# Performance work log

Hardware: AMD Instinct MI355X
Metric: run time of the kernel (lower is better)

Reference implementation:

```python
"""One inference step (DEPTH layers) of a conditioned hybrid decoder: a PoolFormer-style
multi-scale causal pooling mixer and DSA-style indexer-selected sparse GQA attention (NoPE)
run in parallel on the same adaLN-modulated RMSNorm input, merged by per-channel sigmoid
gates, followed by an adaLN-modulated SwiGLU FFN and a final RMSNorm.

Inputs:
  x_prompt (BATCH, SEQ, D_MODEL), x_sample (DEC_BATCH, DEC_SEQ, D_MODEL)
  cache_k, cache_v (DEPTH, N_PHYS, PAGE_SIZE, N_KV_HEADS, HEAD_DIM)   paged
  cache_idx_k (DEPTH, N_PHYS, PAGE_SIZE, IDX_DIM)                      paged
  state_pool (DEPTH, DEC_BATCH, POOL_BUF, POOL_WIDTH)                  last 15 pooling-input rows
  page_table (DEC_BATCH, PAST_LEN // PAGE_SIZE) int32
  c_prompt (BATCH, D_MODEL), c_sample (DEC_BATCH, D_MODEL), then per-layer weights (leading DEPTH axis)
Returns tuple:
  y_prompt (BATCH, SEQ, D_MODEL), y_sample (DEC_BATCH, DEC_SEQ, D_MODEL),
  k_prompt, v_prompt (DEPTH, BATCH, SEQ, N_KV_HEADS, HEAD_DIM), idxk_prompt (DEPTH, BATCH, SEQ, IDX_DIM),
  pool_prompt (DEPTH, BATCH, POOL_BUF, POOL_WIDTH),
  k_sample, v_sample (DEPTH, DEC_BATCH, DEC_SEQ, N_KV_HEADS, HEAD_DIM), idxk_sample (DEPTH, DEC_BATCH, DEC_SEQ, IDX_DIM),
  pool_sample (DEPTH, DEC_BATCH, POOL_BUF, POOL_WIDTH)
"""
import jax, jax.numpy as jnp
from jax import lax

D_MODEL = 2048
BATCH = 2
SEQ = 4096
DEPTH = 1
DEC_BATCH = 128
DEC_SEQ = 4
PAST_LEN = 2048
PAGE_SIZE = 128

POOL_WINDOWS = (2, 4, 8, 16)
N_POOL_GROUPS = 4
POOL_WIDTH = D_MODEL // 2
POOL_GROUP = POOL_WIDTH // N_POOL_GROUPS
POOL_BUF = max(POOL_WINDOWS) - 1
HEAD_DIM = 128
N_HEADS = D_MODEL // HEAD_DIM
N_KV_HEADS = 4
N_GROUP = N_HEADS // N_KV_HEADS
ATTN_WIDTH = N_HEADS * HEAD_DIM
KV_WIDTH = N_KV_HEADS * HEAD_DIM
N_IDX_HEADS = 16
IDX_DIM = 64
TOPK_MAX = 256
Q_BLOCK = 128
D_FF = -(-8 * D_MODEL // (3 * 256)) * 256
RMS_EPS = 1e-6
IN_SIZES = (POOL_WIDTH, ATTN_WIDTH, KV_WIDTH, KV_WIDTH, N_IDX_HEADS * IDX_DIM, IDX_DIM, N_IDX_HEADS, D_MODEL, D_MODEL)
IN_WIDTH = sum(IN_SIZES)


def rmsnorm(x, g):
    xf = x.astype(jnp.float32)
    y = xf * lax.rsqrt(jnp.mean(xf * xf, axis=-1, keepdims=True) + RMS_EPS)
    return (y * g.astype(jnp.float32)).astype(x.dtype)


def modulate(x, g, shift, scale):
    return rmsnorm(x, g) * (1 + scale[:, None]) + shift[:, None]


def adaln(c, w_ada, b_ada):
    mod = jax.nn.silu(c) @ w_ada + b_ada
    return jnp.split(mod, 6, axis=-1)


def split_proj(p):
    outs, o = [], 0
    for s in IN_SIZES:
        outs.append(p[..., o:o + s])
        o += s
    return outs


def pool_mix(seq, start_pos, n_out, w_grp, scale):
    N, R, _ = seq.shape
    cs = jnp.cumsum(jnp.pad(seq.astype(jnp.float32), ((0, 0), (1, 0), (0, 0))), axis=1)
    out_idx = jnp.arange(R - n_out, R)
    pos = start_pos + out_idx
    cur = seq[:, R - n_out:].astype(jnp.float32)
    outs = []
    for g, w in enumerate(POOL_WINDOWS):
        sl = slice(g * POOL_GROUP, (g + 1) * POOL_GROUP)
        cs_g = cs[..., sl]
        lo = jnp.maximum(out_idx + 1 - w, 0)
        win_sum = cs_g[:, out_idx + 1] - cs_g[:, lo]
        cnt = jnp.minimum(pos + 1, w).astype(jnp.float32)
        outs.append(win_sum / cnt[None, :, None] - cur[..., sl])
    d = jnp.stack(outs, axis=2).astype(seq.dtype)
    y = jnp.einsum('ntgc,gce->ntge', d, w_grp).reshape(N, n_out, POOL_WIDTH)
    return y * scale


def indexer_scores(qi, ki, wi):
    dots = jnp.einsum('nthd,nsd->nths', qi, ki, preferred_element_type=jnp.float32) * (IDX_DIM ** -0.5)
    return jnp.einsum('nths,nth->nts', jax.nn.relu(dots), wi.astype(jnp.float32) * (N_IDX_HEADS ** -0.5))


def select_keys(scores, q_pos, topk):
    S = scores.shape[-1]
    vis = jnp.arange(S)[None, :] <= q_pos[:, None]
    masked = jnp.where(vis[None], scores, -jnp.inf)
    _, idx = lax.top_k(masked, topk)
    valid = idx <= q_pos[None, :, None]
    return idx, valid


def sparse_attend(q, k_sel, v_sel, valid):
    N, T = q.shape[:2]
    qg = q.reshape(N, T, N_KV_HEADS, N_GROUP, HEAD_DIM)
    s = jnp.einsum('ntjgd,ntkjd->ntjgk', qg, k_sel, preferred_element_type=jnp.float32) * (HEAD_DIM ** -0.5)
    s = jnp.where(valid[:, :, None, None, :], s, -jnp.inf)
    p = jax.nn.softmax(s, axis=-1).astype(v_sel.dtype)
    o = jnp.einsum('ntjgk,ntkjd->ntjgd', p, v_sel)
    return o.reshape(N, T, ATTN_WIDTH)


def gather_rows(a, i):
    return jax.vmap(lambda ab, ib: ab[ib])(a, i)


def front(x, c, lw):
    mods = adaln(c, lw['w_ada'], lw['b_ada'])
    u = modulate(x, lw['g_norm1'], mods[0], mods[1])
    return mods, split_proj(u @ lw['w_in'])


def back(x, mods, pool_out, attn_out, ga, gb, lw):
    mix = jax.nn.sigmoid(ga) * (pool_out @ lw['w_up_pool']) + jax.nn.sigmoid(gb) * (attn_out @ lw['w_up_attn'])
    h = x + mods[2][:, None] * (mix @ lw['w_out'])
    hn = modulate(h, lw['g_norm2'], mods[3], mods[4])
    gate, up = jnp.split(hn @ lw['w_ffn_in'], 2, axis=-1)
    return h + mods[5][:, None] * ((jax.nn.silu(gate) * up) @ lw['w_ffn_out'])


def layer_prompt(x, c, lw):
    B, T, _ = x.shape
    mods, (pin, q, k, v, qi, ki, wi, ga, gb) = front(x, c, lw)
    seq = jnp.concatenate([jnp.zeros((B, POOL_BUF, POOL_WIDTH), pin.dtype), pin], axis=1)
    pool_out = pool_mix(seq, -POOL_BUF, T, lw['w_pool_grp'], lw['pool_scale'])
    pool_tail = seq[:, -POOL_BUF:]
    q = q.reshape(B, T, N_HEADS, HEAD_DIM)
    k = k.reshape(B, T, N_KV_HEADS, HEAD_DIM)
    v = v.reshape(B, T, N_KV_HEADS, HEAD_DIM)
    qi = qi.reshape(B, T, N_IDX_HEADS, IDX_DIM)
    topk = min(TOPK_MAX, T // 4)
    nb = T // Q_BLOCK

    def blk(args):
        qb, qib, wib, t0 = args
        q_pos = t0 + jnp.arange(Q_BLOCK)
        idx, valid = select_keys(indexer_scores(qib, ki, wib), q_pos, topk)
        return sparse_attend(qb, gather_rows(k, idx), gather_rows(v, idx), valid)

    to_blocks = lambda a: jnp.swapaxes(a.reshape(B, nb, Q_BLOCK, *a.shape[2:]), 0, 1)
    out = lax.map(blk, (to_blocks(q), to_blocks(qi), to_blocks(wi), jnp.arange(nb) * Q_BLOCK))
    attn = jnp.swapaxes(out, 0, 1).reshape(B, T, ATTN_WIDTH)
    y = back(x, mods, pool_out, attn, ga, gb, lw)
    return y, k, v, ki, pool_tail


def layer_sample(x, c, cache_k, cache_v, cache_ik, st_pool, page_table, lw):
    Bn, Tn, _ = x.shape
    page = cache_k.shape[1]
    past = page_table.shape[1] * page
    mods, (pin, q, k, v, qi, ki, wi, ga, gb) = front(x, c, lw)
    seq = jnp.concatenate([st_pool.astype(pin.dtype), pin], axis=1)
    pool_out = pool_mix(seq, past - POOL_BUF, Tn, lw['w_pool_grp'], lw['pool_scale'])
    pool_tail = seq[:, -POOL_BUF:]
    q = q.reshape(Bn, Tn, N_HEADS, HEAD_DIM)
    k = k.reshape(Bn, Tn, N_KV_HEADS, HEAD_DIM)
    v = v.reshape(Bn, Tn, N_KV_HEADS, HEAD_DIM)
    qi = qi.reshape(Bn, Tn, N_IDX_HEADS, IDX_DIM)
    ik_all = jnp.concatenate([cache_ik[page_table].reshape(Bn, past, IDX_DIM).astype(ki.dtype), ki], axis=1)
    topk = min(TOPK_MAX, (past + Tn) // 4)
    q_pos = past + jnp.arange(Tn)
    idx, valid = select_keys(indexer_scores(qi, ik_all, wi), q_pos, topk)
    is_past = (idx < past)[..., None, None]
    ip = jnp.clip(idx, 0, past - 1)
    phys = jax.vmap(lambda pt, i: pt[i])(page_table, ip // page)
    flat = phys * page + ip % page
    inew = jnp.clip(idx - past, 0, Tn - 1)
    k_sel = jnp.where(is_past, cache_k.reshape(-1, N_KV_HEADS, HEAD_DIM)[flat].astype(k.dtype), gather_rows(k, inew))
    v_sel = jnp.where(is_past, cache_v.reshape(-1, N_KV_HEADS, HEAD_DIM)[flat].astype(v.dtype), gather_rows(v, inew))
    attn = sparse_attend(q, k_sel, v_sel, valid)
    y = back(x, mods, pool_out, attn, ga, gb, lw)
    return y, k, v, ki, pool_tail


def setup_inputs(seed: int = 0) -> dict:
    key = jax.random.key(seed)
    ks = jax.random.split(key, 24)
    n_pages = PAST_LEN // PAGE_SIZE
    n_used = DEC_BATCH * n_pages
    n_phys = n_used + n_used // 4
    nrm = lambda k, shape, s=1.0: s * jax.random.normal(k, shape, jnp.float32)
    page_table = jax.random.permutation(ks[0], n_phys)[:n_used].reshape(DEC_BATCH, n_pages).astype(jnp.int32)
    return {
        'x_prompt': nrm(ks[1], (BATCH, SEQ, D_MODEL)),
        'x_sample': nrm(ks[2], (DEC_BATCH, DEC_SEQ, D_MODEL)),
        'cache_k': nrm(ks[3], (DEPTH, n_phys, PAGE_SIZE, N_KV_HEADS, HEAD_DIM)),
        'cache_v': nrm(ks[4], (DEPTH, n_phys, PAGE_SIZE, N_KV_HEADS, HEAD_DIM)),
        'cache_idx_k': nrm(ks[5], (DEPTH, n_phys, PAGE_SIZE, IDX_DIM)),
        'state_pool': nrm(ks[6], (DEPTH, DEC_BATCH, POOL_BUF, POOL_WIDTH)),
        'page_table': page_table,
        'c_prompt': nrm(ks[7], (BATCH, D_MODEL)),
        'c_sample': nrm(ks[8], (DEC_BATCH, D_MODEL)),
        'w_ada': nrm(ks[9], (DEPTH, D_MODEL, 6 * D_MODEL), 0.5 * D_MODEL ** -0.5),
        'b_ada': nrm(ks[10], (DEPTH, 6 * D_MODEL), 0.01),
        'g_norm1': 1.0 + nrm(ks[11], (DEPTH, D_MODEL), 0.1),
        'w_in': nrm(ks[12], (DEPTH, D_MODEL, IN_WIDTH), D_MODEL ** -0.5),
        'w_pool_grp': nrm(ks[13], (DEPTH, N_POOL_GROUPS, POOL_GROUP, POOL_GROUP), POOL_GROUP ** -0.5),
        'pool_scale': 1.0 + nrm(ks[14], (DEPTH, POOL_WIDTH), 0.1),
        'w_up_pool': nrm(ks[15], (DEPTH, POOL_WIDTH, D_MODEL), POOL_WIDTH ** -0.5),
        'w_up_attn': nrm(ks[16], (DEPTH, ATTN_WIDTH, D_MODEL), ATTN_WIDTH ** -0.5),
        'w_out': nrm(ks[17], (DEPTH, D_MODEL, D_MODEL), D_MODEL ** -0.5),
        'g_norm2': 1.0 + nrm(ks[18], (DEPTH, D_MODEL), 0.1),
        'w_ffn_in': nrm(ks[19], (DEPTH, D_MODEL, 2 * D_FF), D_MODEL ** -0.5),
        'w_ffn_out': nrm(ks[20], (DEPTH, D_FF, D_MODEL), D_FF ** -0.5),
        'g_final': 1.0 + nrm(ks[21], (D_MODEL,), 0.1),
    }


def reference(x_prompt, x_sample, cache_k, cache_v, cache_idx_k, state_pool, page_table, c_prompt, c_sample,
              w_ada, b_ada, g_norm1, w_in, w_pool_grp, pool_scale, w_up_pool, w_up_attn, w_out, g_norm2,
              w_ffn_in, w_ffn_out, g_final):
    hp, hs = x_prompt, x_sample
    kp, vp, ip, pp, ksm, vsm, ism, psm = [], [], [], [], [], [], [], []
    for l in range(DEPTH):
        lw = {'w_ada': w_ada[l], 'b_ada': b_ada[l], 'g_norm1': g_norm1[l], 'w_in': w_in[l],
              'w_pool_grp': w_pool_grp[l], 'pool_scale': pool_scale[l], 'w_up_pool': w_up_pool[l],
              'w_up_attn': w_up_attn[l], 'w_out': w_out[l], 'g_norm2': g_norm2[l],
              'w_ffn_in': w_ffn_in[l], 'w_ffn_out': w_ffn_out[l]}
        hp, k1, v1, i1, p1 = layer_prompt(hp, c_prompt, lw)
        hs, k2, v2, i2, p2 = layer_sample(hs, c_sample, cache_k[l], cache_v[l], cache_idx_k[l], state_pool[l], page_table, lw)
        kp.append(k1); vp.append(v1); ip.append(i1); pp.append(p1)
        ksm.append(k2); vsm.append(v2); ism.append(i2); psm.append(p2)
    y_prompt = rmsnorm(hp, g_final)
    y_sample = rmsnorm(hs, g_final)
    k_prompt, v_prompt, idxk_prompt, pool_prompt = jnp.stack(kp), jnp.stack(vp), jnp.stack(ip), jnp.stack(pp)
    k_sample, v_sample, idxk_sample, pool_sample = jnp.stack(ksm), jnp.stack(vsm), jnp.stack(ism), jnp.stack(psm)
    return (y_prompt, y_sample, k_prompt, v_prompt, idxk_prompt, pool_prompt, k_sample, v_sample, idxk_sample, pool_sample)
```

## Files before the change

kernel.hip:

```cpp
#include <hip/hip_runtime.h>
#include <cstdio>
#include <cstdint>

#ifndef PROBE_STREAM_REPS
#define PROBE_STREAM_REPS 1
#endif
#ifndef MK_MULTI
#define MK_MULTI 0
#endif

namespace pg8 {
#define PG8_LAS __attribute__((address_space(3)))
typedef unsigned short bf16_t;
typedef short bf16x8 __attribute__((ext_vector_type(8)));
typedef float f32x4 __attribute__((ext_vector_type(4)));
typedef unsigned u32x4 __attribute__((ext_vector_type(4)));
typedef unsigned u32x2 __attribute__((ext_vector_type(2)));
constexpr int BM = 256, BK = 64, HALF = 128, HTB = HALF * BK * 2, STAGE_BYTES = 8 * HTB, NXCD = 8, WGM = 8;

__host__ __device__ __forceinline__ int lds_byte(int r, int c) { const int st = (r >> 4) * 2 + (c >> 5), rr = r & 15, cc = c & 31, ob = rr * 64 + cc * 2; return st * 1024 + (ob ^ (((ob >> 9) & 1) << 5)); }
__host__ __device__ __forceinline__ void stage_rc(int b, int& R, int& C) { const int st = b / 1024, sb = b % 1024, swz = sb ^ (((sb >> 9) & 1) << 5); R = (st >> 1) * 16 + swz / 64; C = (st & 1) * 32 + (swz % 64) / 2; }
__host__ __device__ __forceinline__ int perm32(int rho) { const int n = rho >> 4, i = rho & 15; return 8 * (i >> 2) + 4 * n + (i & 3); }

struct Unit { int pm, pn, ks; };
struct Gemm { const bf16_t* A; const bf16_t* Bt; };
template <int K_, int LDA_, int LDB_, size_t APN_> struct Shape { static constexpr int K = K_, LDA = LDA_, LDB = LDB_; static constexpr size_t APN = APN_; };
struct SplitOrder {
    int pm0, npm, nN, nks, G, c;
    __host__ __device__ bool next(int i, Unit& u) const { const int L = i * G + c; if (L >= npm * nN * nks) return false; u.pm = pm0 + L % npm; u.pn = (L / npm) % nN; u.ks = L / (npm * nN); return true; }
};

struct StaticOrder {
    int nM, nN, nwg, G, c;
    __host__ __device__ void init(int M, int N, int G_, int c_) { nM = M / BM; nN = N / BM; nwg = nM * nN; G = G_; c = c_; }
    __host__ __device__ bool next(int i, Unit& u) const {
        const long L = (long)i * G + c; if (L >= nwg) return false;
        int wgid = (int)L; { const int q = nwg / NXCD, r = nwg % NXCD, xcd = wgid % NXCD, off = wgid / NXCD; wgid = (xcd < r ? xcd * (q + 1) : r * (q + 1) + (xcd - r) * q) + off; }
        const int nig = WGM * nN, gid = wgid / nig, fm = gid * WGM, gsz = (nM - fm) < WGM ? (nM - fm) : WGM;
        u.pm = fm + ((wgid % nig) % gsz); u.pn = (wgid % nig) / gsz; u.ks = 0; return true;
    }
};

typedef __bf16 bf16x2_n __attribute__((ext_vector_type(2)));
typedef float f32x2_n __attribute__((ext_vector_type(2)));
__device__ __forceinline__ unsigned cvt_pk_bf16(float lo, float hi) { const f32x2_n v = {lo, hi}; return __builtin_bit_cast(unsigned, __builtin_convertvector(v, bf16x2_n)); }

template <class Epi, class SH, class Sched = StaticOrder, bool ALIGN_EPI = true>
__device__ __forceinline__ void gemm_phase(PG8_LAS unsigned char* lds, const Gemm g, const Sched& S, const Epi& E, const int wid, const int lane) {
    const int tid = wid * 64 + lane, wr = wid >> 2, wc = wid & 3, fr = lane & 15, fq = lane >> 4;
    constexpr int K = SH::K, nt = K / BK; static_assert(K % 128 == 0 && K >= 256, "K");
    unsigned voffA[2], voffB[2];
#pragma unroll
    for (int i = 0; i < 2; ++i) { int R, C; stage_rc(tid * 16 + i * 8192, R, C); const int Rb = Epi::PERM ? ((R & ~31) + perm32(R & 31)) : R;
        voffA[i] = (unsigned)(R * SH::LDA + C) * 2u; voffB[i] = (unsigned)(Rb * SH::LDB + C) * 2u; }
    constexpr size_t kstep = (size_t)(BK * 2);
    constexpr size_t hA = (size_t)HALF * SH::LDA * 2, hB = (size_t)HALF * SH::LDB * 2;
    constexpr size_t tA = 2 * hA, tB = 2 * hB;
    const unsigned ldsw = (unsigned)wid * 1024u;
    const int aoff = lds_byte(wr * 64 + fr, fq * 8), boff = lds_byte(wc * 32 + fr, fq * 8);
#define PG8_SA(b, h) (((b) * 2 + (h)) * HTB)
#define PG8_SB(b, h) ((4 + (b) * 2 + (h)) * HTB)
#define PG8_STAGE(bufoff, gbase, voff) do { _Pragma("unroll") for (int _i = 0; _i < 2; ++_i) \
        __builtin_amdgcn_global_load_lds((const unsigned*)((const char*)(gbase) + (voff)[_i]), (PG8_LAS unsigned*)(lds + (bufoff) + ldsw + _i * 8192), 16, 0, 0); } while (0)
#define PG8_LDA(dst, b, h) do { _Pragma("unroll") for (int m = 0; m < 4; ++m) _Pragma("unroll") for (int k = 0; k < 2; ++k) dst[m][k] = *(const PG8_LAS bf16x8*)(lds + PG8_SA(b, h) + aoff + m * 2048 + k * 1024); } while (0)
#define PG8_LDB(dst, b, h) do { _Pragma("unroll") for (int n = 0; n < 2; ++n) _Pragma("unroll") for (int k = 0; k < 2; ++k) dst[n][k] = *(const PG8_LAS bf16x8*)(lds + PG8_SB(b, h) + boff + n * 2048 + k * 1024); } while (0)
#define PG8_MMA(ai, bj, At, Bt) do { __builtin_amdgcn_s_setprio(1); _Pragma("unroll") for (int m = 0; m < 4; ++m) _Pragma("unroll") for (int n = 0; n < 2; ++n) _Pragma("unroll") for (int k = 0; k < 2; ++k) \
        acc[ai][bj][m][n] = __builtin_amdgcn_mfma_f32_16x16x32_bf16(Bt[n][k], At[m][k], acc[ai][bj][m][n], 0, 0, 0); __builtin_amdgcn_s_setprio(0); } while (0)
#define PG8_WAIT_V(n) asm volatile("s_waitcnt vmcnt(" #n ")" ::: "memory")
#define PG8_WAIT_L(n) asm volatile("s_waitcnt lgkmcnt(" #n ")" ::: "memory")
#define PG8_BAR __builtin_amdgcn_s_barrier()
#define PG8_SCHED __builtin_amdgcn_sched_barrier(0)
#define PG8_KTILES(T0, T1) do { \
        _Pragma("nounroll") for (int t = (T0); t < (T1); t += 2) { \
            const bool last = (t == nt - 2); \
            const char* a1 = cA + (size_t)(t + 1) * kstep; \
            const char* a2 = last ? nA : cA + (size_t)(t + 2) * kstep; const char* b2 = last ? nB : cB + (size_t)(t + 2) * kstep; \
            const char* a3 = a2 + kstep; const char* b3 = b2 + kstep; \
            PG8_LDB(B0, 0, 0); PG8_LDB(B1, 0, 1); PG8_SCHED; PG8_LDA(At, 0, 0); PG8_STAGE(PG8_SA(1, 1), a1 + hA, voffA); \
            PG8_WAIT_V(8); PG8_WAIT_L(0); PG8_BAR; PG8_MMA(0, 0, At, B0); PG8_MMA(0, 1, At, B1); PG8_BAR; PG8_SCHED; \
            PG8_LDA(At, 0, 1); PG8_STAGE(PG8_SB(0, 0), b2, voffB); PG8_STAGE(PG8_SB(0, 1), b2 + hB, voffB); PG8_STAGE(PG8_SA(0, 0), a2, voffA); \
            PG8_WAIT_V(8); PG8_WAIT_L(0); PG8_BAR; PG8_MMA(1, 0, At, B0); PG8_MMA(1, 1, At, B1); PG8_BAR; PG8_SCHED; \
            PG8_LDB(B0, 1, 0); PG8_LDB(B1, 1, 1); PG8_SCHED; PG8_LDA(At, 1, 0); PG8_STAGE(PG8_SA(0, 1), a2 + hA, voffA); \
            PG8_WAIT_V(8); PG8_WAIT_L(0); PG8_BAR; PG8_MMA(0, 0, At, B0); PG8_MMA(0, 1, At, B1); PG8_BAR; PG8_SCHED; \
            PG8_LDA(At, 1, 1); PG8_STAGE(PG8_SB(1, 0), b3, voffB); PG8_STAGE(PG8_SB(1, 1), b3 + hB, voffB); PG8_STAGE(PG8_SA(1, 0), a3, voffA); \
            PG8_WAIT_V(8); PG8_WAIT_L(0); PG8_BAR; PG8_MMA(1, 0, At, B0); PG8_MMA(1, 1, At, B1); PG8_BAR; PG8_SCHED; \
        } \
    } while (0)
    Unit cur, nxt; int ui = 0;
    if (!S.next(0, cur)) return;
    f32x4 acc[2][2][4][2];
#pragma unroll
    for (int a = 0; a < 2; ++a)
#pragma unroll
        for (int b = 0; b < 2; ++b)
#pragma unroll
            for (int m = 0; m < 4; ++m)
#pragma unroll
                for (int n = 0; n < 2; ++n) acc[a][b][m][n] = (f32x4){0.f, 0.f, 0.f, 0.f};
    bf16x8 At[4][2], B0[2][2], B1[2][2];
    constexpr size_t ksb = (size_t)K * 2;
    const char* cA = (const char*)g.A + (size_t)cur.pm * tA + (size_t)cur.pn * SH::APN + (size_t)cur.ks * ksb; const char* cB = (const char*)g.Bt + (size_t)cur.pn * tB + (size_t)cur.ks * ksb;
    PG8_STAGE(PG8_SB(0, 0), cB, voffB); PG8_STAGE(PG8_SB(0, 1), cB + hB, voffB); PG8_STAGE(PG8_SA(0, 0), cA, voffA); PG8_STAGE(PG8_SA(0, 1), cA + hA, voffA);
    if (wr == 1) PG8_BAR;
    PG8_WAIT_V(2); PG8_BAR;
    PG8_STAGE(PG8_SB(1, 0), cB + kstep, voffB); PG8_STAGE(PG8_SA(1, 0), cA + kstep, voffA); PG8_STAGE(PG8_SB(1, 1), cB + hB + kstep, voffB);
    PG8_WAIT_V(6); PG8_BAR;
    for (;;) {
        const bool has_next = S.next(ui + 1, nxt);
        const char* nA = has_next ? (const char*)g.A + (size_t)nxt.pm * tA + (size_t)nxt.pn * SH::APN + (size_t)nxt.ks * ksb : cA; const char* nB = has_next ? (const char*)g.Bt + (size_t)nxt.pn * tB + (size_t)nxt.ks * ksb : cB;
        if constexpr (Epi::HAS_MID) { PG8_KTILES(0, Epi::MID_T); E.mid(acc, cur, wr, wc, fr, fq); PG8_KTILES(Epi::MID_T, nt); } else { PG8_KTILES(0, nt); }
        if constexpr (ALIGN_EPI) { if (wr == 0) PG8_BAR; }
        E(acc, cur, wr, wc, fr, fq);
        if (!has_next) break;
#pragma unroll
        for (int a = 0; a < 2; ++a)
#pragma unroll
            for (int b = 0; b < 2; ++b)
#pragma unroll
                for (int m = 0; m < 4; ++m)
#pragma unroll
                    for (int n = 0; n < 2; ++n) acc[a][b][m][n] = (f32x4){0.f, 0.f, 0.f, 0.f};
        cur = nxt; cA = nA; cB = nB; ++ui;
        if constexpr (ALIGN_EPI) { if (wr == 1) PG8_BAR; }
    }
    PG8_WAIT_V(0);
    if constexpr (!ALIGN_EPI) { if (wr == 0) PG8_BAR; }
    PG8_BAR;
#undef PG8_SA
#undef PG8_SB
#undef PG8_STAGE
#undef PG8_LDA
#undef PG8_LDB
#undef PG8_MMA
#undef PG8_WAIT_V
#undef PG8_WAIT_L
#undef PG8_BAR
#undef PG8_SCHED
#undef PG8_KTILES
}
}

constexpr int D = 2048, SEQ = 4096, NB = 2, TP = NB * SEQ, NSEQ = 128, DSEQ = 4, TS = NSEQ * DSEQ, MR = TP + TS;
constexpr int PAST = 2048, PAGE = 128, NPG = PAST / PAGE, NPHYS = 2560;
constexpr int PW = 1024, PG = 256, PBUF = 15;
constexpr int HD = 128, NH = 16, NKV = 4, AW = 2048, KVW = 512;
constexpr int NIH = 16, IDD = 64, QIW = 1024, TOPK = 256;
constexpr int DFF = 5632, NADA = 6 * D, NCOND = NB + NSEQ;
constexpr int INW = 9296, N1 = 9472;
constexpr float EPS = 1e-6f;
constexpr int SKEYS = PAST + DSEQ, SC_S_LD = 2112;
constexpr unsigned NEWFLAG = 1u << 30;
static_assert(MR % 256 == 0 && N1 % 256 == 0 && DFF % 128 == 0, "tiles");

constexpr size_t OUT_Y = 0, OUT_KP = (size_t)MR * D, OUT_VP = OUT_KP + (size_t)TP * KVW, OUT_IKP = OUT_VP + (size_t)TP * KVW, OUT_PP = OUT_IKP + (size_t)TP * IDD,
                 OUT_KS = OUT_PP + (size_t)NB * PBUF * PW, OUT_VS = OUT_KS + (size_t)TS * KVW, OUT_IKS = OUT_VS + (size_t)TS * KVW, OUT_PS = OUT_IKS + (size_t)TS * IDD,
                 OUT_END = OUT_PS + (size_t)NSEQ * PBUF * PW;
static_assert(OUT_END == 29292544, "output size");

constexpr size_t MiB = 1u << 20;
constexpr size_t al(size_t x) { return (x + MiB - 1) / MiB * MiB; }
constexpr size_t WS_CTL = 0, CTL_ZERO_BYTES = MiB;
constexpr size_t WS_W1T = WS_CTL + MiB;
constexpr size_t WS_WUPT = WS_W1T + al((size_t)N1 * D * 2);
constexpr size_t WS_WOUTT = WS_WUPT + al((size_t)D * 3072 * 2);
constexpr size_t WS_WFIT = WS_WOUTT + al((size_t)D * D * 2);
constexpr size_t WS_WFOT = WS_WFIT + al((size_t)2 * DFF * D * 2);
constexpr size_t WS_WGT = WS_WFOT + al((size_t)D * DFF * 2);
constexpr size_t WS_SC = WS_WGT + al((size_t)PW * PG * 2);
constexpr size_t WS_MODS = WS_SC + al((size_t)144 * D * 2);
constexpr size_t WS_U = WS_MODS + al((size_t)NCOND * NADA * 4);
constexpr size_t WS_PIN = WS_U + al((size_t)MR * D * 2);
constexpr size_t WS_Q = WS_PIN + al((size_t)MR * PW * 4);
constexpr size_t WS_KB = WS_Q + al((size_t)MR * AW * 2);
constexpr size_t WS_VB = WS_KB + al((size_t)MR * KVW * 2);
constexpr size_t WS_QI = WS_VB + al((size_t)MR * KVW * 2);
constexpr size_t WS_KI = WS_QI + al((size_t)MR * QIW * 2);
constexpr size_t WS_WI = WS_KI + al((size_t)MR * IDD * 2);
constexpr size_t WS_GA = WS_WI + al((size_t)MR * NIH * 4);
constexpr size_t WS_GB = WS_GA + al((size_t)MR * D * 2);
constexpr size_t WS_DG = WS_GB + al((size_t)MR * D * 2);
constexpr size_t WS_PA = WS_DG + al((size_t)MR * PW * 2);
constexpr size_t WS_MIX = WS_PA + al((size_t)MR * 3072 * 2);
constexpr size_t WS_H = WS_MIX + al((size_t)MR * D * 2);
constexpr size_t WS_ACT = WS_H + al((size_t)MR * D * 4);
constexpr size_t WS_SCP = WS_ACT + al((size_t)MR * DFF * 2);
constexpr size_t WS_SCS = WS_SCP + al((size_t)TP * SEQ * 4);
constexpr size_t WS_SEL = WS_SCS + al((size_t)TS * SC_S_LD * 4);
constexpr size_t WS_CNT = WS_SEL + al((size_t)MR * TOPK * 4);
constexpr size_t WS_K8 = WS_CNT + al((size_t)MR * 4);
constexpr size_t WS_V8 = WS_K8 + al((size_t)TP * KVW);
constexpr size_t WS_KC8 = WS_V8 + al((size_t)TP * KVW);
constexpr size_t WS_VC8 = WS_KC8 + al((size_t)TS * NKV * TOPK * HD);
constexpr size_t WS_IDENT = WS_VC8 + al((size_t)TS * NKV * TOPK * HD);
constexpr size_t WS_END = WS_IDENT + MiB;

constexpr int CW_BAR = 4096;
constexpr int NWAVES = 8;
constexpr int LDS_BYTES = 147456;
constexpr int MISC_OFF = 143360;

#define GAS __attribute__((address_space(1)))
#define LAS __attribute__((address_space(3)))
typedef unsigned short bf16;
typedef unsigned v4u __attribute__((ext_vector_type(4)));
typedef unsigned v2u __attribute__((ext_vector_type(2)));
typedef float f32x4 __attribute__((ext_vector_type(4)));
typedef float f32x16 __attribute__((ext_vector_type(16)));
typedef short bf16x8 __attribute__((ext_vector_type(8)));
typedef unsigned short u16x4 __attribute__((ext_vector_type(4)));
#define LDS_WAIT() asm volatile("s_waitcnt lgkmcnt(0)" ::: "memory")
#define VM_WAIT() asm volatile("s_waitcnt vmcnt(0)" ::: "memory")
using pg8::cvt_pk_bf16;
__device__ __forceinline__ float bf2f(unsigned short b) { return __builtin_bit_cast(float, (unsigned)b << 16); }
__device__ __forceinline__ float sigmoidf_(float x) { return __builtin_amdgcn_rcpf(1.0f + __builtin_amdgcn_exp2f(-1.44269504f * x)); }
__device__ __forceinline__ float siluf_(float x) { return x * sigmoidf_(x); }
__device__ __forceinline__ float relu_(float x) { const int b = __builtin_bit_cast(int, x); return __builtin_bit_cast(float, b > 0 ? b : 0); }

__device__ __forceinline__ int fresh_lane() { unsigned ones = ~0u; asm volatile("" : "+v"(ones)); return (int)__builtin_amdgcn_mbcnt_hi(ones, __builtin_amdgcn_mbcnt_lo(ones, 0u)); }
#define XB_TMO      128
#define XB_XCNT(j)  (256  + 64 * (j))
#define XB_XSUB(j)  (1280 + 64 * (j))
#define XB_XGEN(j)  (2304 + 64 * (j))
#define XB_TOP      3328
#define XB_TOPGEN   3392
#define XCD_BAR_WORDS 3456
#define XB_SPIN_CAP (1u << 18)
__device__ __forceinline__ unsigned xb_ld(unsigned* p)              { return __hip_atomic_load(p, __ATOMIC_RELAXED, __HIP_MEMORY_SCOPE_AGENT); }
__device__ __forceinline__ unsigned xb_add(unsigned* p, unsigned v) { return __hip_atomic_fetch_add(p, v, __ATOMIC_RELAXED, __HIP_MEMORY_SCOPE_AGENT); }
__device__ __forceinline__ unsigned xb_xcc_id() { return (unsigned)__builtin_amdgcn_s_getreg((3 << 11) | 20) & 0xFu; }
#define XB_SPIN(cond, bar) do { unsigned _sp = 0; while (cond) {   \
    if ((++_sp & 255u) == 0u) { if (xb_ld(&(bar)[XB_TMO])) break; if (_sp > XB_SPIN_CAP) { atomicAdd(&(bar)[XB_TMO], 1u); break; } } } } while (0)
struct XcdBarrier { unsigned* bar; unsigned x; volatile LAS unsigned* st; };
__device__ __forceinline__ XcdBarrier xcd_barrier_post(unsigned* bar, volatile LAS unsigned* st, bool leader) {
    XcdBarrier b; b.bar = bar; b.x = xb_xcc_id(); b.st = st;
    if (leader) (void)xb_add(&bar[XB_XCNT(b.x)], 1u);
    return b;
}
__device__ __forceinline__ void xcd_barrier_complete(unsigned* bar, unsigned x, unsigned& nloc, unsigned& nx) {
    const unsigned G = gridDim.x * gridDim.y * gridDim.z;
    unsigned sum, cnt, mine, sp = 0u;
    for (;;) {
        sum = 0u; cnt = 0u; mine = 0u;
#pragma unroll
        for (unsigned j = 0; j < 16; ++j) { const unsigned c = xb_ld(&bar[XB_XCNT(j)]); sum += c; cnt += (c > 0u) ? 1u : 0u; mine = (j == x) ? c : mine; }
        if (sum == G) break;
        __builtin_amdgcn_s_sleep(1);
        if ((++sp & 255u) == 0u) { if (xb_ld(&bar[XB_TMO])) break; if (sp > XB_SPIN_CAP) { atomicAdd(&bar[XB_TMO], 1u); break; } }
    }
    nloc = mine > 0u ? mine : 1u; nx = cnt > 0u ? cnt : 1u;
}
__device__ __forceinline__ void xcd_barrier(const XcdBarrier& b, bool leader) {
    asm volatile("s_waitcnt vmcnt(0)" ::: "memory");
    __syncthreads();
    if (leader) {
        unsigned* bar = b.bar;
        __builtin_amdgcn_s_waitcnt(0);
        unsigned nloc = b.st[0], nx = b.st[1];
        if (nloc == 0u) { xcd_barrier_complete(bar, b.x, nloc, nx); b.st[0] = nloc; b.st[1] = nx; }
        const unsigned old = xb_add(&bar[XB_XSUB(b.x)], 1u);
        const unsigned gen = old / nloc;
        if (old + 1u == (gen + 1u) * nloc) {
            __builtin_amdgcn_fence(__ATOMIC_RELEASE, "agent");
            asm volatile("s_waitcnt vmcnt(0)" ::: "memory");
            const unsigned og = xb_add(&bar[XB_TOP], 1u);
            const unsigned tg = og / nx;
            if (og + 1u == (tg + 1u) * nx) xb_add(&bar[XB_TOPGEN], 1u);
            else XB_SPIN(xb_ld(&bar[XB_TOPGEN]) == tg, bar);
            __builtin_amdgcn_fence(__ATOMIC_ACQUIRE, "agent");
            xb_add(&bar[XB_XGEN(b.x)], 1u);
            asm volatile("s_waitcnt vmcnt(0)" ::: "memory");
        } else {
            XB_SPIN(xb_ld(&bar[XB_XGEN(b.x)]) == gen, bar);
            __builtin_amdgcn_fence(__ATOMIC_ACQUIRE, "agent");
            asm volatile("s_waitcnt vmcnt(0)" ::: "memory");
        }
    }
    __syncthreads();
}

struct Args { const float* in[22]; const int* page_table; float* out; unsigned char* ws; int ph_lo, ph_hi; };
struct Frame {
    LAS unsigned char* lds;
    int tid, lane, wave, vcu, G;
    const float *xp, *xs, *cache_k, *cache_v, *cache_ik, *state_pool, *cp, *cs, *w_ada, *b_ada, *g1, *w_in, *w_grp, *pool_scale, *w_up_pool, *w_up_attn, *w_out, *g2, *w_ffn_in, *w_ffn_out, *g_final;
    const int* page_table;
    float* out; unsigned char* ws;
};
__device__ __forceinline__ int bidx_of(int m) { return m < TP ? (m >> 12) : NB + ((m - TP) >> 2); }
__device__ __forceinline__ const float* xrow_of(const Frame& F, int m) { return m < TP ? F.xp + (size_t)m * D : F.xs + (size_t)(m - TP) * D; }

__device__ __forceinline__ int win_dst_row(int n) { return n < 5120 ? n : (n < 5184 ? 9216 + (n - 5120) : (n < 5200 ? 9280 + (n - 5184) : (n < 7248 ? 5120 + (n - 5200) : 7168 + (n - 7248)))); }
__device__ __forceinline__ int wfi_dst_row(int n) { const int j = n < DFF ? n : n - DFF; return (j >> 7) * 256 + (n < DFF ? 0 : 128) + (j & 127); }
struct TrItem { const float* W; bf16* WT; int K, N, ldt, coff, row_off, map, item; };
__device__ __forceinline__ void p0_load(const TrItem& t, float (&x)[32], int lane) {
    const int nblk = (t.N + 31) / 32, kb = t.item / nblk, nb = t.item % nblk, k0 = 64 * kb, n0 = 32 * nb;
    const int nl = n0 + (lane & 31); const bool ok = nl < t.N;
    const float* p = t.W + (size_t)(k0 + (lane >> 5)) * t.N + (ok ? nl : 0);
#pragma unroll
    for (int i = 0; i < 32; ++i) { const float v = __builtin_nontemporal_load(p + (size_t)(2 * i) * t.N); x[i] = ok ? v : 0.f; }
}
__device__ __forceinline__ void p0_store(const TrItem& t, const float (&x)[32], LAS float* scr, int lane) {
    const int nblk = (t.N + 31) / 32, kb = t.item / nblk, nb = t.item % nblk, k0 = 64 * kb, n0 = 32 * nb;
#pragma unroll
    for (int i = 0; i < 32; ++i) scr[(2 * i + (lane >> 5)) * 33 + (lane & 31)] = x[i];
    LDS_WAIT(); asm volatile("" ::: "memory");
    const int c = lane & 7;
#pragma unroll
    for (int j = 0; j < 4; ++j) { const int n = (lane >> 3) + 8 * j; const LAS float* sp = scr + (8 * c) * 33 + n;
        v4u o; o.x = cvt_pk_bf16(sp[0 * 33], sp[1 * 33]); o.y = cvt_pk_bf16(sp[2 * 33], sp[3 * 33]); o.z = cvt_pk_bf16(sp[4 * 33], sp[5 * 33]); o.w = cvt_pk_bf16(sp[6 * 33], sp[7 * 33]);
        const int ns = n0 + n;
        if (ns < t.N) { const int dr = t.map == 1 ? win_dst_row(ns) : (t.map == 2 ? wfi_dst_row(ns) : ns);
            *(v4u*)(t.WT + (size_t)(t.row_off + dr) * t.ldt + t.coff + k0 + 8 * c) = o; } }
    LDS_WAIT(); asm volatile("" ::: "memory");
}
__device__ __forceinline__ TrItem p0_decode(const Frame& F, int it) {
    bf16* W1T = (bf16*)(F.ws + WS_W1T); bf16* WUPT = (bf16*)(F.ws + WS_WUPT); bf16* WOUTT = (bf16*)(F.ws + WS_WOUTT); bf16* WFIT = (bf16*)(F.ws + WS_WFIT); bf16* WFOT = (bf16*)(F.ws + WS_WFOT); bf16* WGT = (bf16*)(F.ws + WS_WGT);
    constexpr int I_IN = (D / 64) * ((INW + 31) / 32), I_UP = (PW / 64) * (D / 32), I_UA = (AW / 64) * (D / 32), I_OUT = (D / 64) * (D / 32), I_FI = (D / 64) * (2 * DFF / 32), I_FO = (DFF / 64) * (D / 32), I_G1 = (PG / 64) * (PG / 32);
    int r = it;
    if (r < I_FI) return TrItem{F.w_ffn_in, WFIT, D, 2 * DFF, D, 0, 0, 2, r}; r -= I_FI;
    if (r < I_IN) return TrItem{F.w_in, W1T, D, INW, D, 0, 0, 1, r}; r -= I_IN;
    if (r < I_FO) return TrItem{F.w_ffn_out, WFOT, DFF, D, DFF, 0, 0, 0, r}; r -= I_FO;
    if (r < I_UA) return TrItem{F.w_up_attn, WUPT, AW, D, 3072, PW, 0, 0, r}; r -= I_UA;
    if (r < I_OUT) return TrItem{F.w_out, WOUTT, D, D, D, 0, 0, 0, r}; r -= I_OUT;
    if (r < I_UP) return TrItem{F.w_up_pool, WUPT, PW, D, 3072, 0, 0, 0, r}; r -= I_UP;
    const int g = r / I_G1; return TrItem{F.w_grp + (size_t)g * PG * PG, WGT, PG, PG, PG, 0, g * PG, 0, r % I_G1};
}
__device__ __forceinline__ void p0_prologue(Frame& F) {
    LAS float* scr = (LAS float*)(F.lds + F.wave * 16384);
    const int gw = F.vcu * NWAVES + F.wave, NGW = F.G * NWAVES;
    bf16* W1T = (bf16*)(F.ws + WS_W1T);
    constexpr int NITEMS = (D / 64) * ((INW + 31) / 32) + (PW / 64) * (D / 32) + (AW / 64) * (D / 32) + (D / 64) * (D / 32) + (D / 64) * (2 * DFF / 32) + (DFF / 64) * (D / 32) + 4 * (PG / 64) * (PG / 32);
    if (gw < NITEMS) {
        float xa[32], xb[32];
        TrItem ta = p0_decode(F, gw), tb = ta;
        p0_load(ta, xa, F.lane);
        for (int it = gw; it < NITEMS; it += 2 * NGW) {
            const bool hb = it + NGW < NITEMS, ha = it + 2 * NGW < NITEMS;
            if (hb) { tb = p0_decode(F, it + NGW); p0_load(tb, xb, F.lane); }
            p0_store(ta, xa, scr, F.lane);
            if (ha) { ta = p0_decode(F, it + 2 * NGW); p0_load(ta, xa, F.lane); }
            if (hb) p0_store(tb, xb, scr, F.lane);
        }
    }
    for (int i = gw * 64 + F.lane; i < 176 * 256; i += NGW * 64) *(v4u*)(W1T + (size_t)INW * D + (size_t)i * 8) = (v4u){0u, 0u, 0u, 0u};
    if (gw == 0) { unsigned* idn = (unsigned*)(F.ws + WS_IDENT); for (int i = F.lane; i < TOPK; i += 64) idn[i] = (unsigned)i; }
    for (int i = gw * 64 + F.lane; i < NCOND * NADA / 4; i += NGW * 64) *(f32x4*)((float*)(F.ws + WS_MODS) + (size_t)i * 4) = (f32x4){0.f, 0.f, 0.f, 0.f};
    bf16* SC = (bf16*)(F.ws + WS_SC);
    for (int i = gw * 64 + F.lane; i < 144 * D / 4; i += NGW * 64) { const int row = i / (D / 4), c4 = (i % (D / 4)) * 4;
        f32x4 v = (f32x4){0.f, 0.f, 0.f, 0.f};
        if (row < NB) v = *(const f32x4*)(F.cp + (size_t)row * D + c4); else if (row < NCOND) v = *(const f32x4*)(F.cs + (size_t)(row - NB) * D + c4);
        v2u o; o.x = cvt_pk_bf16(siluf_(v.x), siluf_(v.y)); o.y = cvt_pk_bf16(siluf_(v.z), siluf_(v.w)); *(v2u*)(SC + (size_t)row * D + c4) = o; }
    for (int i = gw * 64 + F.lane; i < NSEQ * 11 * (PW / 4); i += NGW * 64) { const int n = i / (11 * (PW / 4)), rem = i % (11 * (PW / 4)), j = rem / (PW / 4), c4 = (rem % (PW / 4)) * 4;
        *(f32x4*)(F.out + OUT_PS + ((size_t)n * PBUF + j) * PW + c4) = *(const f32x4*)(F.state_pool + ((size_t)n * PBUF + 4 + j) * PW + c4); }
}

constexpr int ADA_LD = 72;
__device__ __forceinline__ void p1_adaln(Frame& F) {
    const int lane = F.lane, r16 = lane & 15, g = lane >> 4, w = F.wave, tid = F.tid;
    const bf16* SC = (const bf16*)(F.ws + WS_SC); float* MODS = (float*)(F.ws + WS_MODS);
    LAS bf16* scb = (LAS bf16*)F.lds;
    for (int it = (int)blockIdx.x; it < 2 * (NADA / 128); it += F.G) {
        const int cb = it % (NADA / 128), kh = it / (NADA / 128), c0 = kh * (D / 128), cend = c0 + D / 128;
        const int n0 = cb * 128 + 16 * w;
        f32x4 acc[9];
#pragma unroll
        for (int rt = 0; rt < 9; ++rt) acc[rt] = (f32x4){0.f, 0.f, 0.f, 0.f};
        const float* wp = F.w_ada + (size_t)(8 * g) * NADA + n0 + r16;
        float xw[4][2][8]; v4u scr[3];
#pragma unroll
        for (int b = 0; b < 2; ++b)
#pragma unroll
            for (int ks = 0; ks < 2; ++ks)
#pragma unroll
                for (int j = 0; j < 8; ++j) xw[b][ks][j] = __builtin_nontemporal_load(wp + (size_t)(64 * (c0 + b) + 32 * ks + j) * NADA);
        __syncthreads();
#pragma unroll
        for (int p = 0; p < 3; ++p) { const int i = tid + 512 * p; if (i < 144 * 8) *(LAS v4u*)(scb + (i >> 3) * ADA_LD + (i & 7) * 8) = *(const v4u*)(SC + (size_t)(i >> 3) * D + 64 * c0 + (i & 7) * 8); }
        __syncthreads();
#pragma unroll 1
        for (int c = c0; c < cend; c += 4) {
#pragma unroll
            for (int h4 = 0; h4 < 4; ++h4) {
                const int cc = c + h4, cur = h4, n2 = (h4 + 2) & 3, lcur = h4 & 1, lnxt = lcur ^ 1; const bool more = cc + 1 < cend, more2 = cc + 2 < cend;
                if (more2) {
#pragma unroll
                    for (int ks = 0; ks < 2; ++ks)
#pragma unroll
                        for (int j = 0; j < 8; ++j) xw[n2][ks][j] = __builtin_nontemporal_load(wp + (size_t)(64 * (cc + 2) + 32 * ks + j) * NADA); }
                if (more) {
#pragma unroll
                    for (int p = 0; p < 3; ++p) { const int i = tid + 512 * p; if (i < 144 * 8) scr[p] = *(const v4u*)(SC + (size_t)(i >> 3) * D + 64 * (cc + 1) + (i & 7) * 8); } }
                const LAS bf16* sb = scb + lcur * 144 * ADA_LD + r16 * ADA_LD + 8 * g;
#pragma unroll
                for (int ks = 0; ks < 2; ++ks) { const float* x = xw[cur][ks];
                    v4u bw; bw.x = cvt_pk_bf16(x[0], x[1]); bw.y = cvt_pk_bf16(x[2], x[3]); bw.z = cvt_pk_bf16(x[4], x[5]); bw.w = cvt_pk_bf16(x[6], x[7]);
                    const bf16x8 bfrag = __builtin_bit_cast(bf16x8, bw);
#pragma unroll
                    for (int rt = 0; rt < 9; ++rt) { const bf16x8 af = *(const LAS bf16x8*)(sb + rt * 16 * ADA_LD + 32 * ks); acc[rt] = __builtin_amdgcn_mfma_f32_16x16x32_bf16(af, bfrag, acc[rt], 0, 0, 0); } }
                if (more) {
#pragma unroll
                    for (int p = 0; p < 3; ++p) { const int i = tid + 512 * p; if (i < 144 * 8) *(LAS v4u*)(scb + lnxt * 144 * ADA_LD + (i >> 3) * ADA_LD + (i & 7) * 8) = scr[p]; } }
                __syncthreads();
            }
        }
        const float bias = kh == 0 ? F.b_ada[n0 + r16] : 0.f;
#pragma unroll
        for (int rt = 0; rt < 9; ++rt)
#pragma unroll
            for (int i = 0; i < 4; ++i) { const int row = 16 * rt + 4 * g + i; if (row < NCOND) (void)__hip_atomic_fetch_add(MODS + (size_t)row * NADA + n0 + r16, acc[rt][i] + bias, __ATOMIC_RELAXED, __HIP_MEMORY_SCOPE_AGENT); }
    }
    __syncthreads();
}

__device__ __forceinline__ float wave_sum(float v) {
#pragma unroll
    for (int o = 1; o < 64; o <<= 1) v += __shfl_xor(v, o);
    return v;
}
template <int NSLAB>
__device__ __forceinline__ void modulate_row(const float* xrow, const float* g, const float* shift, const float* scale, bf16* orow, int lane, const float* slab, const float* gate, float* hrow) {
    f32x4 v[8]; float ss = 0.f;
#pragma unroll
    for (int j = 0; j < 8; ++j) { const int c = 4 * lane + 256 * j; v[j] = *(const f32x4*)(xrow + c);
        if (NSLAB > 0) { f32x4 a = (f32x4){0.f, 0.f, 0.f, 0.f};
#pragma unroll
            for (int sidx = 0; sidx < NSLAB; ++sidx) a += *(const f32x4*)(slab + (size_t)sidx * TS * D + c);
            v[j] += *(const f32x4*)(gate + c) * a; *(f32x4*)(hrow + c) = v[j]; }
        ss += (v[j].x * v[j].x + v[j].y * v[j].y) + (v[j].z * v[j].z + v[j].w * v[j].w); }
    const float rstd = 1.0f / sqrtf(wave_sum(ss) * (1.0f / D) + EPS);
#pragma unroll
    for (int j = 0; j < 8; ++j) { const int c = 4 * lane + 256 * j;
        const f32x4 gg = *(const f32x4*)(g + c), sh = *(const f32x4*)(shift + c), sc = *(const f32x4*)(scale + c);
        const f32x4 o = (v[j] * rstd * gg) * (sc + 1.0f) + sh;
        v2u w; w.x = cvt_pk_bf16(o.x, o.y); w.y = cvt_pk_bf16(o.z, o.w); *(v2u*)(orow + c) = w; }
}
template <int NSLAB>
__device__ __forceinline__ void final_norm_row(const float* xrow, const float* g, float* orow, int lane, const float* slab, const float* gate) {
    f32x4 v[8]; float ss = 0.f;
#pragma unroll
    for (int j = 0; j < 8; ++j) { const int c = 4 * lane + 256 * j; v[j] = *(const f32x4*)(xrow + c);
        if (NSLAB > 0) { f32x4 a = (f32x4){0.f, 0.f, 0.f, 0.f};
#pragma unroll
            for (int sidx = 0; sidx < NSLAB; ++sidx) a += *(const f32x4*)(slab + (size_t)sidx * TS * D + c);
            v[j] += *(const f32x4*)(gate + c) * a; }
        ss += (v[j].x * v[j].x + v[j].y * v[j].y) + (v[j].z * v[j].z + v[j].w * v[j].w); }
    const float rstd = 1.0f / sqrtf(wave_sum(ss) * (1.0f / D) + EPS);
#pragma unroll
    for (int j = 0; j < 8; ++j) { const int c = 4 * lane + 256 * j; const f32x4 gg = *(const f32x4*)(g + c); *(f32x4*)(orow + c) = v[j] * rstd * gg; }
}


__device__ __forceinline__ void row_load(f32x4 (&v)[8], const float* xrow, int lane) {
#pragma unroll
    for (int j = 0; j < 8; ++j) v[j] = *(const f32x4*)(xrow + 4 * lane + 256 * j);
}
__device__ __forceinline__ float row_rstd(const f32x4 (&v)[8]) {
    float ss = 0.f;
#pragma unroll
    for (int j = 0; j < 8; ++j) ss += (v[j].x * v[j].x + v[j].y * v[j].y) + (v[j].z * v[j].z + v[j].w * v[j].w);
    return 1.0f / sqrtf(wave_sum(ss) * (1.0f / D) + EPS);
}
__device__ __forceinline__ void row_store_mod(const f32x4 (&v)[8], float rstd, const float* g, const float* shift, const float* scale, bf16* orow, int lane) {
#pragma unroll
    for (int j = 0; j < 8; ++j) { const int c = 4 * lane + 256 * j;
        const f32x4 gg = *(const f32x4*)(g + c), sh = *(const f32x4*)(shift + c), sc = *(const f32x4*)(scale + c);
        const f32x4 o = (v[j] * rstd * gg) * (sc + 1.0f) + sh;
        v2u w; w.x = cvt_pk_bf16(o.x, o.y); w.y = cvt_pk_bf16(o.z, o.w); *(v2u*)(orow + c) = w; }
}
__device__ __forceinline__ void row_store_final(const f32x4 (&v)[8], float rstd, const float* g, float* orow, int lane) {
#pragma unroll
    for (int j = 0; j < 8; ++j) { const int c = 4 * lane + 256 * j; const f32x4 gg = *(const f32x4*)(g + c); *(f32x4*)(orow + c) = v[j] * rstd * gg; }
}
template <int NSLAB>
__device__ __forceinline__ f32x4 coop_row(const Frame& F, const float* xrow, const float* slab, const float* gate, LAS float* red, float& rstd) {
    const int c = 256 * F.wave + 4 * F.lane;
    f32x4 a = (f32x4){0.f, 0.f, 0.f, 0.f};
#pragma unroll
    for (int sidx = 0; sidx < NSLAB; ++sidx) a += *(const f32x4*)(slab + (size_t)sidx * TS * D + c);
    const f32x4 v = *(const f32x4*)(xrow + c) + *(const f32x4*)(gate + c) * a;
    const float ss = wave_sum((v.x * v.x + v.y * v.y) + (v.z * v.z + v.w * v.w));
    if (F.lane == 0) red[F.wave] = ss;
    __syncthreads();
    float t = 0.f;
#pragma unroll
    for (int w = 0; w < NWAVES; ++w) t += red[w];
    rstd = 1.0f / sqrtf(t * (1.0f / D) + EPS);
    return v;
}

__device__ __forceinline__ void st_bf16x8(bf16* p, const f32x4 a, const f32x4 b) { v4u w; w.x = cvt_pk_bf16(a[0], a[1]); w.y = cvt_pk_bf16(a[2], a[3]); w.z = cvt_pk_bf16(b[0], b[1]); w.w = cvt_pk_bf16(b[2], b[3]); *(v4u*)p = w; }
__device__ __forceinline__ v2u pk_fp8x8(const f32x4 a, const f32x4 b) { v2u w; int t = __builtin_amdgcn_cvt_pk_fp8_f32(a[0], a[1], 0, false); w.x = (unsigned)__builtin_amdgcn_cvt_pk_fp8_f32(a[2], a[3], t, true);
    t = __builtin_amdgcn_cvt_pk_fp8_f32(b[0], b[1], 0, false); w.y = (unsigned)__builtin_amdgcn_cvt_pk_fp8_f32(b[2], b[3], t, true); return w; }
__device__ __forceinline__ f32x4 sig4(const f32x4 a) { return (f32x4){sigmoidf_(a[0]), sigmoidf_(a[1]), sigmoidf_(a[2]), sigmoidf_(a[3])}; }
__device__ __forceinline__ void ld_bf16x8(const bf16* p, f32x4& a, f32x4& b) { const v4u w = *(const v4u*)p;
    a = (f32x4){__builtin_bit_cast(float, w.x << 16), __builtin_bit_cast(float, w.x & 0xffff0000u), __builtin_bit_cast(float, w.y << 16), __builtin_bit_cast(float, w.y & 0xffff0000u)};
    b = (f32x4){__builtin_bit_cast(float, w.z << 16), __builtin_bit_cast(float, w.z & 0xffff0000u), __builtin_bit_cast(float, w.w << 16), __builtin_bit_cast(float, w.w & 0xffff0000u)}; }

struct EpiIn {
    static constexpr bool PERM = true, HAS_MID = false; int mid_t;
    float* out; float* pin; bf16 *q, *kb, *vb, *qi, *ga, *gb, *ki; float* wi; unsigned char *k8, *v8;
    __device__ __forceinline__ void mid(pg8::f32x4 (&)[2][2][4][2], const pg8::Unit&, int, int, int, int) const {}
#define EPI_LOOP(BODY) _Pragma("unroll") for (int ai = 0; ai < 2; ++ai) _Pragma("unroll") for (int m = 0; m < 4; ++m) { const int r = row0 + ai * 128 + m * 16; _Pragma("unroll") for (int bj = 0; bj < 2; ++bj) { \
        const int cl = cl0 + bj * 128; const f32x4 v0 = acc[ai][bj][m][0], v1 = acc[ai][bj][m][1]; BODY } }
    __device__ __forceinline__ void operator()(const pg8::f32x4 (&acc)[2][2][4][2], const pg8::Unit& u, int wr, int wc, int fr, int fq) const {
        const int pn = u.pn, row0 = u.pm * 256 + wr * 64 + fr, cl0 = wc * 32 + 8 * fq;
        if (pn < 4) {
            EPI_LOOP({ const int c = pn * 256 + cl; float* p = pin + (size_t)r * PW + c; *(f32x4*)p = v0; *(f32x4*)(p + 4) = v1;
                if (r < TP) { const int t = r & (SEQ - 1); if (t >= SEQ - PBUF) { float* o = out + OUT_PP + ((size_t)(r >> 12) * PBUF + (t - (SEQ - PBUF))) * PW + c; *(f32x4*)o = v0; *(f32x4*)(o + 4) = v1; } }
                else { const int rr = r - TP; float* o = out + OUT_PS + ((size_t)(rr >> 2) * PBUF + 11 + (rr & 3)) * PW + c; *(f32x4*)o = v0; *(f32x4*)(o + 4) = v1; } })
        } else if (pn >= 12 && pn < 16) { const bool isv = pn >= 14; const int cb = ((pn - 12) & 1) * 256; bf16* hb = isv ? vb : kb; unsigned char* h8 = isv ? v8 : k8;
            float* op = out + (isv ? OUT_VP : OUT_KP); float* os = out + (isv ? OUT_VS : OUT_KS);
            EPI_LOOP({ const int c = cb + cl; st_bf16x8(hb + (size_t)r * KVW + c, v0, v1);
                float* o = r < TP ? op + (size_t)r * KVW + c : os + (size_t)(r - TP) * KVW + c; *(f32x4*)o = v0; *(f32x4*)(o + 4) = v1;
                if (r < TP) { const int d0 = c & 127; *(v2u*)(h8 + (size_t)r * KVW + (isv ? c : (c & ~127) + ((d0 >> 3) & 3) * 32 + (d0 >> 5) * 8)) = pk_fp8x8(v0, v1); } })
        } else if (pn >= 36) {
            EPI_LOOP({ if (cl < IDD) { st_bf16x8(ki + (size_t)r * IDD + cl, v0, v1);
                           float* o = r < TP ? out + OUT_IKP + (size_t)r * IDD + cl : out + OUT_IKS + (size_t)(r - TP) * IDD + cl; *(f32x4*)o = v0; *(f32x4*)(o + 4) = v1; }
                       else if (cl < IDD + NIH) { float* o = wi + (size_t)r * NIH + (cl - IDD); *(f32x4*)o = v0; *(f32x4*)(o + 4) = v1; } })
        } else if (pn < 12) { bf16* qb = q + (pn - 4) * 256;
            EPI_LOOP({ st_bf16x8(qb + (size_t)r * AW + cl, v0, v1); })
        } else if (pn < 20) { bf16* qb = qi + (pn - 16) * 256;
            EPI_LOOP({ st_bf16x8(qb + (size_t)r * QIW + cl, v0, v1); })
        } else if (pn < 36) { bf16* gp = (pn < 28 ? ga + (pn - 20) * 256 : gb + (pn - 28) * 256);
            EPI_LOOP({ st_bf16x8(gp + (size_t)r * D + cl, sig4(v0), sig4(v1)); })
        }
    }
#undef EPI_LOOP
};
struct EpiPool {
    static constexpr bool PERM = true, HAS_MID = false; int mid_t;
    bf16* pa; const float* scale;
    __device__ __forceinline__ void mid(pg8::f32x4 (&)[2][2][4][2], const pg8::Unit&, int, int, int, int) const {}
    __device__ __forceinline__ void operator()(const pg8::f32x4 (&acc)[2][2][4][2], const pg8::Unit& u, int wr, int wc, int fr, int fq) const {
        const int row0 = u.pm * 256 + wr * 64 + fr, c0 = u.pn * 256 + wc * 32 + 8 * fq;
        f32x4 s[2][2];
#pragma unroll
        for (int bj = 0; bj < 2; ++bj) { s[bj][0] = *(const f32x4*)(scale + c0 + bj * 128); s[bj][1] = *(const f32x4*)(scale + c0 + bj * 128 + 4); }
#pragma unroll
        for (int ai = 0; ai < 2; ++ai)
#pragma unroll
            for (int m = 0; m < 4; ++m) { const int r = row0 + ai * 128 + m * 16;
#pragma unroll
                for (int bj = 0; bj < 2; ++bj) st_bf16x8(pa + (size_t)r * 3072 + c0 + bj * 128, acc[ai][bj][m][0] * s[bj][0], acc[ai][bj][m][1] * s[bj][1]); }
    }
};
template <bool SECOND> struct EpiMix {
    static constexpr bool PERM = true, HAS_MID = false; int mid_t;
    const bf16* gate; float* t1; bf16* mix;
    __device__ __forceinline__ void mid(pg8::f32x4 (&)[2][2][4][2], const pg8::Unit&, int, int, int, int) const {}
    __device__ __forceinline__ void operator()(const pg8::f32x4 (&acc)[2][2][4][2], const pg8::Unit& u, int wr, int wc, int fr, int fq) const {
        const int row0 = u.pm * 256 + wr * 64 + fr, c0 = u.pn * 256 + wc * 32 + 8 * fq;
#pragma unroll
        for (int ai = 0; ai < 2; ++ai)
#pragma unroll
            for (int m = 0; m < 4; ++m) { const size_t ro = (size_t)(row0 + ai * 128 + m * 16) * D + c0;
#pragma unroll
                for (int bj = 0; bj < 2; ++bj) { f32x4 b0, b1; ld_bf16x8(gate + ro + bj * 128, b0, b1); float* tp = t1 + ro + bj * 128;
                    (void)tp;
                    if (!SECOND) st_bf16x8(mix + ro + bj * 128, acc[ai][bj][m][0] * b0, acc[ai][bj][m][1] * b1);
                    else { f32x4 x0, x1; ld_bf16x8(mix + ro + bj * 128, x0, x1); st_bf16x8(mix + ro + bj * 128, x0 + acc[ai][bj][m][0] * b0, x1 + acc[ai][bj][m][1] * b1); } }
                if (m & 1) asm volatile("" ::: "memory"); }
    }
};
struct EpiMixFused {
    static constexpr bool PERM = true, HAS_MID = true; static constexpr int MID_T = PW / 64; int mid_t;
    const bf16 *ga, *gb; bf16* mix;
    __device__ __forceinline__ void mid(pg8::f32x4 (&acc)[2][2][4][2], const pg8::Unit& u, int wr, int wc, int fr, int fq) const {
        int row0 = u.pm * 256 + wr * 64 + fr, c0 = u.pn * 256 + wc * 32 + 8 * fq;
        asm volatile("" : "+v"(row0), "+v"(c0));
#pragma unroll
        for (int ai = 0; ai < 2; ++ai)
#pragma unroll
            for (int m = 0; m < 4; ++m) { const size_t ro = (size_t)(row0 + ai * 128 + m * 16) * D + c0;
#pragma unroll
                for (int bj = 0; bj < 2; ++bj) { f32x4 a0, a1, b0, b1; ld_bf16x8(ga + ro + bj * 128, a0, a1); ld_bf16x8(gb + ro + bj * 128, b0, b1);
#pragma unroll
                    for (int i = 0; i < 4; ++i) { acc[ai][bj][m][0][i] *= a0[i] * __builtin_amdgcn_rcpf(b0[i]); acc[ai][bj][m][1][i] *= a1[i] * __builtin_amdgcn_rcpf(b1[i]); } }
                asm volatile("" ::: "memory"); }
    }
    __device__ __forceinline__ void operator()(const pg8::f32x4 (&acc)[2][2][4][2], const pg8::Unit& u, int wr, int wc, int fr, int fq) const {
        const int row0 = u.pm * 256 + wr * 64 + fr, c0 = u.pn * 256 + wc * 32 + 8 * fq;
#pragma unroll
        for (int ai = 0; ai < 2; ++ai)
#pragma unroll
            for (int m = 0; m < 4; ++m) { const size_t ro = (size_t)(row0 + ai * 128 + m * 16) * D + c0;
#pragma unroll
                for (int bj = 0; bj < 2; ++bj) { f32x4 b0, b1; ld_bf16x8(gb + ro + bj * 128, b0, b1); st_bf16x8(mix + ro + bj * 128, acc[ai][bj][m][0] * b0, acc[ai][bj][m][1] * b1); }
                if (m & 1) asm volatile("" ::: "memory"); }
    }
};
struct EpiRes {
    static constexpr bool PERM = false, HAS_MID = false; int mid_t;
    const float *base_p, *base_s; float* o; const float* mods; int moff;
    __device__ __forceinline__ void mid(pg8::f32x4 (&)[2][2][4][2], const pg8::Unit&, int, int, int, int) const {}
    __device__ __forceinline__ void operator()(const pg8::f32x4 (&acc)[2][2][4][2], const pg8::Unit& u, int wr, int wc, int fr, int fq) const {
        const int row0 = u.pm * 256 + wr * 64 + fr, c0 = u.pn * 256 + wc * 32 + 4 * fq;
#pragma unroll
        for (int ai = 0; ai < 2; ++ai)
#pragma unroll
            for (int m = 0; m < 4; ++m) { const int r = row0 + ai * 128 + m * 16;
                const float* bp = (r < TP ? base_p + (size_t)r * D : base_s + (size_t)(r - TP) * D) + c0; const float* mp = mods + (size_t)bidx_of(r) * NADA + moff + c0; float* op = o + (size_t)r * D + c0;
#pragma unroll
                for (int bj = 0; bj < 2; ++bj)
#pragma unroll
                    for (int n = 0; n < 2; ++n) { const int co = bj * 128 + n * 16; *(f32x4*)(op + co) = *(const f32x4*)(bp + co) + *(const f32x4*)(mp + co) * acc[ai][bj][m][n]; }
                if (m & 1) asm volatile("" ::: "memory"); }
    }
};
template <bool GATED> struct EpiSlab {
    static constexpr bool PERM = false, HAS_MID = false; int mid_t;
    float* slab; const bf16 *ga, *gb; int gsplit;
    __device__ __forceinline__ void mid(pg8::f32x4 (&)[2][2][4][2], const pg8::Unit&, int, int, int, int) const {}
    __device__ __forceinline__ void operator()(const pg8::f32x4 (&acc)[2][2][4][2], const pg8::Unit& u, int wr, int wc, int fr, int fq) const {
        const int row0 = u.pm * 256 + wr * 64 + fr, c0 = u.pn * 256 + wc * 32 + 4 * fq;
        const bf16* gt = u.ks < gsplit ? ga : gb;
#pragma unroll
        for (int ai = 0; ai < 2; ++ai)
#pragma unroll
            for (int m = 0; m < 4; ++m) { const int r = row0 + ai * 128 + m * 16; float* op = slab + ((size_t)u.ks * TS + (r - TP)) * D + c0;
#pragma unroll
                for (int bj = 0; bj < 2; ++bj)
#pragma unroll
                    for (int n = 0; n < 2; ++n) { const int co = bj * 128 + n * 16; f32x4 v = acc[ai][bj][m][n];
                        if (GATED) { const v2u w = *(const v2u*)(gt + (size_t)r * D + c0 + co);
                            v *= (f32x4){__builtin_bit_cast(float, w.x << 16), __builtin_bit_cast(float, w.x & 0xffff0000u), __builtin_bit_cast(float, w.y << 16), __builtin_bit_cast(float, w.y & 0xffff0000u)}; }
                        *(f32x4*)(op + co) = v; }
                if (m & 1) asm volatile("" ::: "memory"); }
    }
};
struct EpiFfn {
    static constexpr bool PERM = true, HAS_MID = false; int mid_t;
    bf16* act;
    __device__ __forceinline__ void mid(pg8::f32x4 (&)[2][2][4][2], const pg8::Unit&, int, int, int, int) const {}
    __device__ __forceinline__ void operator()(const pg8::f32x4 (&acc)[2][2][4][2], const pg8::Unit& u, int wr, int wc, int fr, int fq) const {
        const int row0 = u.pm * 256 + wr * 64 + fr, c0 = u.pn * 128 + wc * 32 + 8 * fq;
#pragma unroll
        for (int ai = 0; ai < 2; ++ai)
#pragma unroll
            for (int m = 0; m < 4; ++m) { const int r = row0 + ai * 128 + m * 16; f32x4 o0, o1;
#pragma unroll
                for (int i = 0; i < 4; ++i) { o0[i] = siluf_(acc[ai][0][m][0][i]) * acc[ai][1][m][0][i]; o1[i] = siluf_(acc[ai][0][m][1][i]) * acc[ai][1][m][1][i]; }
                st_bf16x8(act + (size_t)r * DFF + c0, o0, o1); }
    }
};

template <int G>
__device__ __forceinline__ void pool_d_block(const float* PIN, bf16* DG, int b, int t0, int lane) {
    constexpr int W = 2 << G, HL = W - 1, c = G * PG;
    f32x4 x[16 + HL];
#pragma unroll
    for (int j = 0; j < 16 + HL; ++j) { const int t = t0 - HL + j; x[j] = t >= 0 ? *(const f32x4*)(PIN + (size_t)(b * SEQ + t) * PW + c + 4 * lane) : (f32x4){0.f, 0.f, 0.f, 0.f}; }
    f32x4 sw = x[0];
#pragma unroll
    for (int j = 1; j <= HL; ++j) sw += x[j];
#pragma unroll
    for (int i = 0; i < 16; ++i) { const int t = t0 + i; if (i > 0) sw += x[HL + i] - x[i - 1];
        const float cnt = (float)(t + 1 < W ? t + 1 : W); const f32x4 d = sw * (1.0f / cnt) - x[HL + i];
        v2u o; o.x = cvt_pk_bf16(d.x, d.y); o.y = cvt_pk_bf16(d.z, d.w); *(v2u*)(DG + ((size_t)G * MR + b * SEQ + t) * PG + 4 * lane) = o; }
}
__device__ __forceinline__ void p3_pool_d(Frame& F) {
    const int gw = F.vcu * NWAVES + F.wave, NGW = F.G * NWAVES, lane = F.lane;
    const float* PIN = (const float*)(F.ws + WS_PIN); bf16* DG = (bf16*)(F.ws + WS_DG);
    for (int job = gw; job < 4 * (TP / 16); job += NGW) { const int g = job / (TP / 16), blk = job % (TP / 16), b = blk / (SEQ / 16), t0 = (blk % (SEQ / 16)) * 16;
        if (g == 0) pool_d_block<0>(PIN, DG, b, t0, lane); else if (g == 1) pool_d_block<1>(PIN, DG, b, t0, lane); else if (g == 2) pool_d_block<2>(PIN, DG, b, t0, lane); else pool_d_block<3>(PIN, DG, b, t0, lane); }
    for (int m = TP + gw; m < MR; m += NGW) {
#pragma unroll
        for (int g = 0; g < 4; ++g) { const int w = 2 << g, c = g * PG + 4 * lane;
            const int rr = m - TP, n = rr >> 2, tt = rr & 3; const f32x4 cur = *(const f32x4*)(PIN + (size_t)m * PW + c); f32x4 sm = cur;
#pragma unroll
            for (int j = 1; j < w; ++j) { const int q = PBUF + tt - j;
                sm += q >= PBUF ? *(const f32x4*)(PIN + (size_t)(TP + 4 * n + q - PBUF) * PW + c) : *(const f32x4*)(F.state_pool + ((size_t)n * PBUF + q) * PW + c); }
            const f32x4 d = sm * (1.0f / (float)w) - cur;
            v2u o; o.x = cvt_pk_bf16(d.x, d.y); o.y = cvt_pk_bf16(d.z, d.w); *(v2u*)(DG + ((size_t)g * MR + m) * PG + 4 * lane) = o; }
    }
}

constexpr int QS_LD = QIW + 8;
__device__ __forceinline__ void idx_item(Frame& F, int qrow0  , int kt_lo, int kt_hi) {
    const int lane = F.lane, q = lane & 31, h = lane >> 5;
    const bf16* QI = (const bf16*)(F.ws + WS_QI); const bf16* KI = (const bf16*)(F.ws + WS_KI); const float* WI = (const float*)(F.ws + WS_WI);
    LAS bf16* Qs = (LAS bf16*)F.lds;
    __syncthreads();
    const bf16* kbase = KI + (size_t)((qrow0 & ~(SEQ - 1)) + q) * IDD + 8 * h;
    bf16x8 an[4];
    { const int kt0 = kt_lo + F.wave; if (kt0 < kt_hi) {
#pragma unroll
        for (int ks = 0; ks < 4; ++ks) an[ks] = *(const bf16x8*)(kbase + (size_t)kt0 * 32 * IDD + 16 * ks); } }
#pragma unroll
    for (int i = 0; i < 8; ++i) { const int ch = F.tid + 512 * i, r = ch >> 7, c8 = (ch & 127) * 8;
        *(LAS v4u*)(Qs + r * QS_LD + c8) = *(const v4u*)(QI + (size_t)(qrow0 + r) * QIW + c8); }
    LAS float* Ws = (LAS float*)(F.lds + 32 * QS_LD * 2);
    { const int hq = F.tid & 31, hh = F.tid >> 5; Ws[F.tid] = WI[(size_t)(qrow0 + hq) * NIH + hh] * 0.03125f; }
    __syncthreads();
    for (int kt = kt_lo + F.wave; kt < kt_hi; kt += NWAVES) {
        bf16x8 a[4];
#pragma unroll
        for (int ks = 0; ks < 4; ++ks) a[ks] = an[ks];
        if (kt + NWAVES < kt_hi) {
#pragma unroll
            for (int ks = 0; ks < 4; ++ks) an[ks] = *(const bf16x8*)(kbase + (size_t)(kt + NWAVES) * 32 * IDD + 16 * ks); }
        f32x16 sc;
#pragma unroll
        for (int i = 0; i < 16; ++i) sc[i] = 0.f;
        const LAS bf16* qb = Qs + q * QS_LD + 8 * h;
#pragma unroll 4
        for (int hd = 0; hd < NIH; ++hd) {
            f32x16 c;
#pragma unroll
            for (int i = 0; i < 16; ++i) c[i] = 0.f;
#pragma unroll
            for (int ks = 0; ks < 4; ++ks) { const bf16x8 b = *(const LAS bf16x8*)(qb + hd * IDD + 16 * ks); c = __builtin_amdgcn_mfma_f32_32x32x16_bf16(a[ks], b, c, 0, 0, 0); }
            const float wh = Ws[hd * 32 + q];
#pragma unroll
            for (int i = 0; i < 16; ++i) sc[i] += relu_(c[i]) * wh;
        }
        float* sp = (float*)(F.ws + WS_SCP) + (size_t)(qrow0 + q) * SEQ + kt * 32 + 4 * h;
#pragma unroll
        for (int a4 = 0; a4 < 4; ++a4) *(f32x4*)(sp + 8 * a4) = (f32x4){sc[4 * a4], sc[4 * a4 + 1], sc[4 * a4 + 2], sc[4 * a4 + 3]};
    }
}
__device__ __forceinline__ void idx_sample_item(Frame& F, int n, int kt_lo, int kt_hi) {
    const int lane = F.lane, q = lane & 31, h = lane >> 5;
    const bf16* QI = (const bf16*)(F.ws + WS_QI); const bf16* KI = (const bf16*)(F.ws + WS_KI); const float* WI = (const float*)(F.ws + WS_WI);
    bf16x8 qa[2][4]; f32x4 wr[2][4];
#pragma unroll
    for (int rt = 0; rt < 2; ++rt) { const bf16* qp = QI + (size_t)(TP + 4 * n + 2 * rt + (q >> 4)) * QIW + (q & 15) * IDD + 8 * h;
#pragma unroll
        for (int ks = 0; ks < 4; ++ks) qa[rt][ks] = *(const bf16x8*)(qp + 16 * ks);
#pragma unroll
        for (int a = 0; a < 4; ++a) wr[rt][a] = *(const f32x4*)(WI + (size_t)(TP + 4 * n + 2 * rt + (a >> 1)) * NIH + 8 * (a & 1) + 4 * h) * 0.03125f; }
    f32x4 cur[8], nxt[8];
    int kt = kt_lo + F.wave;
    if (kt < kt_hi && kt < PAST / 32) { const int pg = F.page_table[n * NPG + (kt >> 2)]; const float* kp = F.cache_ik + ((size_t)pg * PAGE + ((kt & 3) * 32 + q)) * IDD + 8 * h;
#pragma unroll
        for (int ks = 0; ks < 4; ++ks) { cur[2 * ks] = *(const f32x4*)(kp + 16 * ks); cur[2 * ks + 1] = *(const f32x4*)(kp + 16 * ks + 4); } }
    for (; kt < kt_hi; kt += NWAVES) {
        bf16x8 kf[4];
        const int ktn = kt + NWAVES; const bool pn = ktn < kt_hi && ktn < PAST / 32;
        if (pn) { const int pg = F.page_table[n * NPG + (ktn >> 2)]; const float* kp = F.cache_ik + ((size_t)pg * PAGE + ((ktn & 3) * 32 + q)) * IDD + 8 * h;
#pragma unroll
            for (int ks = 0; ks < 4; ++ks) { nxt[2 * ks] = *(const f32x4*)(kp + 16 * ks); nxt[2 * ks + 1] = *(const f32x4*)(kp + 16 * ks + 4); } }
        if (kt < PAST / 32) {
#pragma unroll
            for (int ks = 0; ks < 4; ++ks) { const f32x4 x0 = cur[2 * ks], x1 = cur[2 * ks + 1];
                v4u t; t.x = cvt_pk_bf16(x0.x, x0.y); t.y = cvt_pk_bf16(x0.z, x0.w); t.z = cvt_pk_bf16(x1.x, x1.y); t.w = cvt_pk_bf16(x1.z, x1.w); kf[ks] = __builtin_bit_cast(bf16x8, t); } }
        else { const int s = kt * 32 + q; const bf16* kp = KI + (size_t)(TP + 4 * n + ((s - PAST) & 3)) * IDD + 8 * h;
#pragma unroll
            for (int ks = 0; ks < 4; ++ks) kf[ks] = *(const bf16x8*)(kp + 16 * ks); }
#pragma unroll
        for (int rt = 0; rt < 2; ++rt) {
            f32x16 c;
#pragma unroll
            for (int i = 0; i < 16; ++i) c[i] = 0.f;
#pragma unroll
            for (int ks = 0; ks < 4; ++ks) c = __builtin_amdgcn_mfma_f32_32x32x16_bf16(qa[rt][ks], kf[ks], c, 0, 0, 0);
            float p0 = 0.f, p1 = 0.f;
#pragma unroll
            for (int i = 0; i < 8; ++i) { p0 += relu_(c[i]) * wr[rt][i >> 2][i & 3]; p1 += relu_(c[8 + i]) * wr[rt][2 + (i >> 2)][i & 3]; }
            p0 += __shfl_xor(p0, 32); p1 += __shfl_xor(p1, 32);
            float* sp = (float*)(F.ws + WS_SCS) + (size_t)(4 * n + 2 * rt + h) * SC_S_LD + kt * 32 + q;
            *sp = h ? p1 : p0;
        }
        if (pn) {
#pragma unroll
            for (int j = 0; j < 8; ++j) cur[j] = nxt[j]; }
    }
}
__device__ __forceinline__ void p3_indexer(Frame& F) {
    for (int it = F.vcu; it < 256; it += F.G) { const int b = it >> 7, x = it & 127, y = 127 - x;
        idx_item(F, b * SEQ + 32 * x, 0, (x + 2) >> 1);
        idx_item(F, b * SEQ + 32 * y, (y + 2) >> 1, y + 1); }
    __syncthreads();
    for (int it = F.vcu; it < 2 * NSEQ; it += F.G) { const int n = it >> 1, hf = it & 1; idx_sample_item(F, n, hf ? 33 : 0, hf ? 65 : 33); }
}

constexpr int AT_WAVE_LDS = 17920;
__device__ __forceinline__ void sample_copy(Frame& F, int m, int kvh) {
    int lane = fresh_lane(); asm volatile("" : "+v"(lane));
    const int half = lane >> 5, d0 = 4 * (lane & 31), nseq = (m - TP) >> 2;
    const unsigned* sel = (const unsigned*)(F.ws + WS_SEL) + (size_t)m * TOPK;
    unsigned char* kc = F.ws + WS_KC8 + ((size_t)(m - TP) * NKV + kvh) * (TOPK * HD);
    unsigned char* vc = F.ws + WS_VC8 + ((size_t)(m - TP) * NKV + kvh) * (TOPK * HD);
    const int kpos = ((d0 >> 3) & 3) * 32 + (d0 >> 5) * 8 + (d0 & 7);
    const bf16* KB = (const bf16*)(F.ws + WS_KB); const bf16* VB = (const bf16*)(F.ws + WS_VB);
    const v4u sl4 = *(const v4u*)(sel + 4 * lane);
#pragma unroll 1
    for (int p0 = 0; p0 < TOPK / 2; p0 += 16) {
        unsigned e[16]; f32x4 xk[16], xv[16];
#pragma unroll
        for (int i = 0; i < 16; ++i) { const int src = (p0 + i) >> 1;
            const unsigned r0 = (unsigned)__builtin_amdgcn_readlane((int)((i & 1) ? sl4.z : sl4.x), src), r1 = (unsigned)__builtin_amdgcn_readlane((int)((i & 1) ? sl4.w : sl4.y), src);
            e[i] = half ? r1 : r0; }
#pragma unroll
        for (int i = 0; i < 16; ++i) {
            if (e[i] < NEWFLAG) { const size_t ro = ((size_t)e[i] * NKV + kvh) * HD + d0; xk[i] = *(const f32x4*)(F.cache_k + ro); xv[i] = *(const f32x4*)(F.cache_v + ro); }
            else { const size_t ro = (size_t)(TP + 4 * nseq + (e[i] & 3u)) * KVW + kvh * HD + d0; const v2u a = *(const v2u*)(KB + ro), b = *(const v2u*)(VB + ro);
                xk[i] = (f32x4){__builtin_bit_cast(float, a.x << 16), __builtin_bit_cast(float, a.x & 0xffff0000u), __builtin_bit_cast(float, a.y << 16), __builtin_bit_cast(float, a.y & 0xffff0000u)};
                xv[i] = (f32x4){__builtin_bit_cast(float, b.x << 16), __builtin_bit_cast(float, b.x & 0xffff0000u), __builtin_bit_cast(float, b.y << 16), __builtin_bit_cast(float, b.y & 0xffff0000u)}; } }
#pragma unroll
        for (int i = 0; i < 16; ++i) { const int slot = 2 * (p0 + i) + half;
            int t = __builtin_amdgcn_cvt_pk_fp8_f32(xk[i][0], xk[i][1], 0, false); *(unsigned*)(kc + slot * HD + kpos) = (unsigned)__builtin_amdgcn_cvt_pk_fp8_f32(xk[i][2], xk[i][3], t, true);
            t = __builtin_amdgcn_cvt_pk_fp8_f32(xv[i][0], xv[i][1], 0, false); *(unsigned*)(vc + slot * HD + d0) = (unsigned)__builtin_amdgcn_cvt_pk_fp8_f32(xv[i][2], xv[i][3], t, true); }
    }
}
__device__ __forceinline__ int lane_count_total7(int cv) {
    int t = 0;
#pragma unroll
    for (int b = 0; b < 7; ++b) t += __popcll(__ballot((cv >> b) & 1)) << b;
    return t;
}
__device__ __forceinline__ int lane_count_total(int cv) {
    int t = 0;
#pragma unroll
    for (int b = 0; b < 5; ++b) t += __popcll(__ballot((cv >> b) & 1)) << b;
    return t;
}
struct TkSlot { bool att, smp; int j, m, nvalid; };
__device__ __forceinline__ TkSlot tk_decode(int slot, int nP, int nS, int wave, int gw, int NGW) {
    TkSlot t; int k;
    if (wave & 4) { t.smp = slot < 2 * nS; k = t.smp ? slot : slot - 2 * nS; } else { t.smp = slot >= nP; k = t.smp ? slot - nP : slot; }
    t.att = t.smp && (k & 1); if (t.smp) k >>= 1;
    t.j = gw + k * NGW;
    t.m = t.smp ? TP + (t.j >> 2) : (t.j & ~2047) + ((t.j >> 11) & 1 ? 2047 - (t.j & 2047) : (t.j & 2047));
    t.nvalid = t.smp ? PAST + 1 + ((t.m - TP) & 3) : (t.m & (SEQ - 1)) + 1;
    return t;
}
__device__ __forceinline__ const float* tk_scores(const Frame& F, const TkSlot& t) { return t.smp ? (const float*)(F.ws + WS_SCS) + (size_t)(t.m - TP) * SC_S_LD : (const float*)(F.ws + WS_SCP) + (size_t)t.m * SEQ; }
__device__ __forceinline__ void tk_load(float (&v)[64], const float* sp, int nvalid, int lane) {
    const int nreg = (nvalid + 63) >> 6;
#pragma unroll
    for (int i = 0; i < 64; ++i) { const int s = i * 64 + lane; const bool ok = i < nreg && s < nvalid; v[i] = ok ? sp[s] : -INFINITY; }
}
__device__ __forceinline__ void p4_topk(Frame& F) {
    const int gw = F.vcu * NWAVES + F.wave, NGW = F.G * NWAVES;
    unsigned* SEL = (unsigned*)(F.ws + WS_SEL); unsigned* CNT = (unsigned*)(F.ws + WS_CNT);
    const int nP = gw < TP ? (TP - gw + NGW - 1) / NGW : 0, nS = gw < TS * NKV ? (TS * NKV - gw + NGW - 1) / NGW : 0;
    LAS unsigned char* wl = F.lds + F.wave * AT_WAVE_LDS;
    bool pre = false;
#pragma unroll 1
    for (int slot = 0; slot < nP + 2 * nS; ++slot) {
        const TkSlot cur = tk_decode(slot, nP, nS, F.wave, gw, NGW);
        if (cur.att) { sample_copy(F, TP + (cur.j >> 2), cur.j & 3); continue; }
        int lane = fresh_lane(); asm volatile("" : "+v"(lane));
        const bool smp = cur.smp; const int m = cur.m, nvalid = cur.nvalid;
        unsigned* sel = SEL + (size_t)m * TOPK;
        if (nvalid <= TOPK) {
#pragma unroll
            for (int j = 0; j < 4; ++j) { const int s = lane + 64 * j; sel[s] = s < nvalid ? (unsigned)s : 0u; }
            if (lane == 0) CNT[m] = (unsigned)nvalid;
            continue;
        }
        const int nreg = (nvalid + 63) >> 6;
        float v[64];
        if (pre) {
#pragma unroll
            for (int i = 0; i < 64; ++i) { const int s_ = i * 64 + lane; v[i] = (i < nreg && s_ < nvalid) ? ((const LAS float*)wl)[s_] : -INFINITY; }
            LDS_WAIT();
        } else tk_load(v, tk_scores(F, cur), nvalid, lane);
        pre = false;
        {
            int ns = slot + 1; TkSlot nx = cur; bool have = false;
            if (ns < nP + 2 * nS) { nx = tk_decode(ns, nP, nS, F.wave, gw, NGW); if (nx.att) { ++ns; if (ns < nP + 2 * nS) { nx = tk_decode(ns, nP, nS, F.wave, gw, NGW); have = true; } } else have = true; }
            if (have && !nx.att && nx.nvalid > TOPK) { const float* np_ = tk_scores(F, nx) + 4 * lane; const int nch = (nx.nvalid + 255) >> 8;
#pragma unroll
                for (int c = 0; c < 16; ++c) if (c < nch) __builtin_amdgcn_global_load_lds((const unsigned*)(np_ + c * 256), (LAS unsigned*)(wl + c * 1024), 16, 0, 0);
                pre = true; } }
        float mx = -INFINITY, mn = INFINITY;
#pragma unroll
        for (int i = 0; i < 64; ++i) { const int s = i * 64 + lane; const bool ok = s < nvalid; mx = fmaxf(mx, v[i]); mn = ok ? fminf(mn, v[i]) : mn; }
#pragma unroll
        for (int o = 1; o < 64; o <<= 1) { mx = fmaxf(mx, __shfl_xor(mx, o)); mn = fminf(mn, __shfl_xor(mn, o)); }
        float flo = mn, fhi = __builtin_bit_cast(float, __builtin_bit_cast(unsigned, mx) + (mx >= 0.f ? 1u : 0xffffffffu));
        if (mx == 0.f) fhi = 1e-30f;
        float tau = flo; bool exact = false;
        for (int it = 0; it < 200; ++it) {
            const float mid = 0.5f * flo + 0.5f * fhi;
            if (!(mid > flo && mid < fhi)) break;
            unsigned b0 = 0u, b1 = 0u;
#pragma unroll
            for (int blk = 0; blk < 4; ++blk) if (blk * 16 < nreg) {
#pragma unroll
                for (int i = 0; i < 16; ++i) { const int ii = blk * 16 + i; const unsigned d = __builtin_bit_cast(unsigned, v[ii] - mid);
                    if (blk < 2) b0 = __builtin_amdgcn_alignbit(b0, d, 31); else b1 = __builtin_amdgcn_alignbit(b1, d, 31); } }
            const int nproc = nreg > 48 ? 64 : (nreg > 32 ? 48 : (nreg > 16 ? 32 : 16));
            const int c = nproc * 64 - lane_count_total7(__popc(b0) + __popc(b1));
            if (c == TOPK) { tau = mid; exact = true; break; }
            if (c > TOPK) flo = mid; else fhi = mid;
            tau = flo;
        }
        int base = 0;
        const int n0 = smp ? (m - TP) >> 2 : 0;
        unsigned ptv = 0u; if (smp && lane < NPG) ptv = (unsigned)F.page_table[n0 * NPG + lane];
#pragma unroll
        for (int blk = 0; blk < 4; ++blk) if (blk * 16 < nreg) {
#pragma unroll
            for (int i = 0; i < 16; ++i) { const int ii = blk * 16 + i; const bool s_ = exact ? v[ii] >= tau : v[ii] > tau;
                const unsigned long long mk = __ballot(s_); const int pos = base + __builtin_amdgcn_mbcnt_hi((unsigned)(mk >> 32), __builtin_amdgcn_mbcnt_lo((unsigned)mk, 0u));
                if (s_) { const int s = ii * 64 + lane; unsigned e = (unsigned)s;
                    if (smp) e = s < PAST ? (unsigned)__builtin_amdgcn_readlane((int)ptv, (ii >> 1) & 15) * PAGE + (s & 127) : NEWFLAG + (unsigned)(s - PAST);
                    sel[pos] = e; }
                base += __popcll(mk); } }
        if (!exact) {
#pragma unroll
            for (int blk = 0; blk < 4; ++blk) if (blk * 16 < nreg) {
#pragma unroll
                for (int i = 0; i < 16; ++i) { const int ii = blk * 16 + i; const bool s_ = v[ii] == tau;
                    const unsigned long long mk = __ballot(s_); const int pos = base + __builtin_amdgcn_mbcnt_hi((unsigned)(mk >> 32), __builtin_amdgcn_mbcnt_lo((unsigned)mk, 0u));
                    if (s_ && pos < TOPK) { const int s = ii * 64 + lane; unsigned e = (unsigned)s;
                        if (smp) e = s < PAST ? (unsigned)__builtin_amdgcn_readlane((int)ptv, (ii >> 1) & 15) * PAGE + (s & 127) : NEWFLAG + (unsigned)(s - PAST);
                        sel[pos] = e; }
                    base += __popcll(mk); } }
        }
        if (lane == 0) CNT[m] = TOPK;
        if (smp) { VM_WAIT(); } asm volatile("" ::: "memory");
    }
}

#define AT_WAITV(n) asm volatile("s_waitcnt vmcnt(" #n ")" ::: "memory")
__device__ __forceinline__ void at_issue_tile(const char* kb, const char* vb, unsigned rstride, unsigned ilb, LAS unsigned char* ringp, int j, int lane) {
    const unsigned q = (unsigned)lane >> 3, p8 = (unsigned)lane & 7u;
    unsigned a0 = ilb + 2u * (j < 8 ? (unsigned)(32 * j) + q : (unsigned)((2 * (j - 8) + (int)(q >> 2)) * 16) + (q & 3u)); asm volatile("" : "+v"(a0));
    unsigned e0, e1, e2, e3;
    if (j < 8) asm volatile("ds_read_u16 %0, %4\n\tds_read_u16 %1, %4 offset:16\n\tds_read_u16 %2, %4 offset:32\n\tds_read_u16 %3, %4 offset:48\n\ts_waitcnt lgkmcnt(0)"
                            : "=&v"(e0), "=&v"(e1), "=&v"(e2), "=&v"(e3) : "v"(a0) : "memory");
    else       asm volatile("ds_read_u16 %0, %4\n\tds_read_u16 %1, %4 offset:8\n\tds_read_u16 %2, %4 offset:16\n\tds_read_u16 %3, %4 offset:24\n\ts_waitcnt lgkmcnt(0)"
                            : "=&v"(e0), "=&v"(e1), "=&v"(e2), "=&v"(e3) : "v"(a0) : "memory");
    const unsigned e[4] = {e0, e1, e2, e3};
#pragma unroll
    for (int i = 0; i < 4; ++i) {
        const unsigned ch = p8 ^ ((4u * (unsigned)i + (q >> 1)) & 7u);
        const char* src = (j < 8 ? kb : vb) + (e[i] * rstride + 16u * ch);
        __builtin_amdgcn_global_load_lds((const unsigned*)src, (LAS unsigned*)(ringp + (j & 3) * 4096 + i * 1024), 16, 0, 0);
    }
}
__device__ __forceinline__ long q_to_fp8(const bf16x8 qv) { const v4u w = __builtin_bit_cast(v4u, qv);
    int t = __builtin_amdgcn_cvt_pk_fp8_f32(__builtin_bit_cast(float, w.x << 16), __builtin_bit_cast(float, w.x & 0xffff0000u), 0, false);
    const unsigned lo = (unsigned)__builtin_amdgcn_cvt_pk_fp8_f32(__builtin_bit_cast(float, w.y << 16), __builtin_bit_cast(float, w.y & 0xffff0000u), t, true);
    t = __builtin_amdgcn_cvt_pk_fp8_f32(__builtin_bit_cast(float, w.z << 16), __builtin_bit_cast(float, w.z & 0xffff0000u), 0, false);
    const unsigned hi = (unsigned)__builtin_amdgcn_cvt_pk_fp8_f32(__builtin_bit_cast(float, w.w << 16), __builtin_bit_cast(float, w.w & 0xffff0000u), t, true);
    return (long)(((unsigned long long)hi << 32) | lo); }
__device__ __forceinline__ void attn_stream(Frame& F, int m0, int kvh, int count, LAS unsigned char* wl, bool sample) {
    if (count <= 0) return;
    int lane_ = fresh_lane(); asm volatile("" : "+v"(lane_));
    const int lane = lane_, r16 = lane & 15, g = lane >> 4;
    const bf16* Q = (const bf16*)(F.ws + WS_Q);
    const unsigned* SEL = sample ? (const unsigned*)(F.ws + WS_IDENT) - (size_t)m0 * TOPK : (const unsigned*)(F.ws + WS_SEL);
    const size_t pbase = (size_t)(m0 & ~(SEQ - 1));
    const char* kb = sample ? (const char*)(F.ws + WS_KC8) + ((size_t)(m0 - TP) * NKV + kvh) * (TOPK * HD) : (const char*)(F.ws + WS_K8) + pbase * KVW + kvh * HD;
    const char* vb = sample ? (const char*)(F.ws + WS_VC8) + ((size_t)(m0 - TP) * NKV + kvh) * (TOPK * HD) : (const char*)(F.ws + WS_V8) + pbase * KVW + kvh * HD;
    const unsigned rstride = sample ? (unsigned)HD : (unsigned)KVW;
    const unsigned wlb = (unsigned)(size_t)wl, ringb = wlb + 1024u;
    LAS unsigned char* ringp = wl + 1024;
    const unsigned kx = ((unsigned)r16 >> 1) & 7u;
    const unsigned kl = ringb + 128u * (unsigned)r16 + 16u * ((2u * (unsigned)g) ^ kx);
    const unsigned vr = 8u * (unsigned)g + (((unsigned)lane & 15u) >> 1), vx = (vr >> 1) & 7u;
    const unsigned vl = ringb + 128u * vr + 8u * ((unsigned)lane & 1u);
    long q8[4]; bf16x8 qn[4]; v4u seln;
    { const v4u s4 = *(const v4u*)(SEL + (size_t)m0 * TOPK + 4 * lane);
      v2u pk; pk.x = (s4.x & 0xffffu) | (s4.y << 16); pk.y = (s4.z & 0xffffu) | (s4.w << 16);
      asm volatile("ds_write_b64 %0, %1\n\ts_waitcnt lgkmcnt(0)" :: "v"(wlb + 8u * lane), "v"(pk) : "memory");
      const bf16* qp = Q + (size_t)m0 * AW + (kvh * 4 + (r16 & 3)) * HD + 8 * g;
#pragma unroll
      for (int ks = 0; ks < 4; ++ks) q8[ks] = q_to_fp8(*(const bf16x8*)(qp + 32 * ks)); }
    at_issue_tile(kb, vb, rstride, wlb, ringp, 0, lane); at_issue_tile(kb, vb, rstride, wlb, ringp, 1, lane); at_issue_tile(kb, vb, rstride, wlb, ringp, 2, lane);
    for (int k = 0; k < count; ++k) {
        const int m = m0 + k; const bool has_next = k + 1 < count;
        const unsigned ilb = wlb + 512u * (k & 1), iln = wlb + 512u * ((k + 1) & 1);
        const unsigned cnt = (!sample && (unsigned)((m & (SEQ - 1)) + 1) < (unsigned)TOPK) ? (unsigned)((m & (SEQ - 1)) + 1) : (unsigned)TOPK;
        f32x4 S[16], O[8];
#pragma unroll
        for (int c = 0; c < 8; ++c) O[c] = (f32x4){0.f, 0.f, 0.f, 0.f};
        float sum = 0.f;
#pragma clang loop unroll(full)
        for (int j = 0; j < 16; ++j) {
            if (j == 14) { if (has_next) AT_WAITV(8); else AT_WAITV(4); }
            else if (j == 15) { if (has_next) AT_WAITV(8); else AT_WAITV(0); }
            else AT_WAITV(8);
            if (j < 8) {
#pragma unroll
                for (int sub = 0; sub < 2; ++sub) {
                    unsigned ab = kl + (unsigned)(j & 3) * 4096u + 2048u * sub; asm volatile("" : "+v"(ab));
                    v4u a0, a1;
                    asm volatile("ds_read_b128 %0, %2\n\tds_read_b128 %1, %3\n\ts_waitcnt lgkmcnt(0)" : "=&v"(a0), "=&v"(a1) : "v"(ab), "v"(ab ^ 16u) : "memory");
                    f32x4 c = (f32x4){0.f, 0.f, 0.f, 0.f};
                    c = __builtin_amdgcn_mfma_f32_16x16x32_fp8_fp8((long)(((unsigned long long)a0.y << 32) | a0.x), q8[0], c, 0, 0, 0);
                    c = __builtin_amdgcn_mfma_f32_16x16x32_fp8_fp8((long)(((unsigned long long)a0.w << 32) | a0.z), q8[1], c, 0, 0, 0);
                    c = __builtin_amdgcn_mfma_f32_16x16x32_fp8_fp8((long)(((unsigned long long)a1.y << 32) | a1.x), q8[2], c, 0, 0, 0);
                    c = __builtin_amdgcn_mfma_f32_16x16x32_fp8_fp8((long)(((unsigned long long)a1.w << 32) | a1.z), q8[3], c, 0, 0, 0);
                    S[2 * j + sub] = c;
                }
                if (j == 7) {
                    constexpr float SCL = 0.08838834764831845f * 1.4426950408889634f;
                    if (cnt < (unsigned)TOPK) {
#pragma unroll
                        for (int kt = 0; kt < 16; ++kt)
#pragma unroll
                            for (int i = 0; i < 4; ++i) { const unsigned slot = kt * 16 + 4 * g + i; S[kt][i] = slot < cnt ? S[kt][i] : -INFINITY; } }
                    float mx = -INFINITY;
#pragma unroll
                    for (int kt = 0; kt < 16; ++kt)
#pragma unroll
                        for (int i = 0; i < 4; ++i) mx = fmaxf(mx, S[kt][i]);
                    mx = fmaxf(mx, __shfl_xor(mx, 16)); mx = fmaxf(mx, __shfl_xor(mx, 32));
                    const float nm = -mx * SCL;
#pragma unroll
                    for (int kt = 0; kt < 16; ++kt)
#pragma unroll
                        for (int i = 0; i < 4; ++i) { const float p = __builtin_amdgcn_exp2f(__builtin_fmaf(S[kt][i], SCL, nm)); S[kt][i] = p; sum += p; }
                    sum += __shfl_xor(sum, 16); sum += __shfl_xor(sum, 32);
                }
            } else {
                const int ks = j - 8;
                int t = __builtin_amdgcn_cvt_pk_fp8_f32(S[2 * ks][0], S[2 * ks][1], 0, false); const unsigned plo = (unsigned)__builtin_amdgcn_cvt_pk_fp8_f32(S[2 * ks][2], S[2 * ks][3], t, true);
                t = __builtin_amdgcn_cvt_pk_fp8_f32(S[2 * ks + 1][0], S[2 * ks + 1][1], 0, false); const unsigned phi = (unsigned)__builtin_amdgcn_cvt_pk_fp8_f32(S[2 * ks + 1][2], S[2 * ks + 1][3], t, true);
                const long pf = (long)(((unsigned long long)phi << 32) | plo);
                unsigned vtb = vl + (unsigned)(j & 3) * 4096u; asm volatile("" : "+v"(vtb));
                v2u b[8];
                asm volatile("ds_read_b64_tr_b8 %0, %8\n\tds_read_b64_tr_b8 %1, %9\n\tds_read_b64_tr_b8 %2, %10\n\tds_read_b64_tr_b8 %3, %11\n\t"
                             "ds_read_b64_tr_b8 %4, %12\n\tds_read_b64_tr_b8 %5, %13\n\tds_read_b64_tr_b8 %6, %14\n\tds_read_b64_tr_b8 %7, %15\n\ts_waitcnt lgkmcnt(0)"
                             : "=&v"(b[0]), "=&v"(b[1]), "=&v"(b[2]), "=&v"(b[3]), "=&v"(b[4]), "=&v"(b[5]), "=&v"(b[6]), "=&v"(b[7])
                             : "v"(vtb + 16u * (0u ^ vx)), "v"(vtb + 16u * (1u ^ vx)), "v"(vtb + 16u * (2u ^ vx)), "v"(vtb + 16u * (3u ^ vx)),
                               "v"(vtb + 16u * (4u ^ vx)), "v"(vtb + 16u * (5u ^ vx)), "v"(vtb + 16u * (6u ^ vx)), "v"(vtb + 16u * (7u ^ vx)) : "memory");
#pragma unroll
                for (int c = 0; c < 8; ++c) O[c] = __builtin_amdgcn_mfma_f32_16x16x32_fp8_fp8(pf, (long)(((unsigned long long)b[c].y << 32) | b[c].x), O[c], 0, 0, 0);
            }
            if (j == 4 && has_next) {
                seln = *(const v4u*)(SEL + (size_t)(m + 1) * TOPK + 4 * lane);
                const bf16* qp = Q + (size_t)(m + 1) * AW + (kvh * 4 + (r16 & 3)) * HD + 8 * g;
#pragma unroll
                for (int ks = 0; ks < 4; ++ks) qn[ks] = *(const bf16x8*)(qp + 32 * ks);
            }
            if (j == 12 && has_next) {
                v2u pk; pk.x = (seln.x & 0xffffu) | (seln.y << 16); pk.y = (seln.z & 0xffffu) | (seln.w << 16);
                asm volatile("ds_write_b64 %0, %1\n\ts_waitcnt lgkmcnt(0)" :: "v"(iln + 8u * lane), "v"(pk) : "memory");
            }
            if (j + 3 < 16) at_issue_tile(kb, vb, rstride, ilb, ringp, j + 3, lane);
            else if (has_next) at_issue_tile(kb, vb, rstride, iln, ringp, j + 3 - 16, lane);
        }
        float inv[4];
#pragma unroll
        for (int i = 0; i < 4; ++i) inv[i] = 1.0f / __shfl(sum, i);
        const unsigned ob = ringb + 3u * 4096u;
        if (g == 0) {
#pragma unroll
            for (int c = 0; c < 8; ++c)
#pragma unroll
                for (int i = 0; i < 4; ++i) { const unsigned hv = cvt_pk_bf16(O[c][i] * inv[i], 0.f);
                    asm volatile("ds_write_b16 %0, %1" :: "v"(ob + 2u * (unsigned)(i * HD + 16 * c + r16)), "v"(hv) : "memory"); }
        }
        v4u ov;
        asm volatile("s_waitcnt lgkmcnt(0)\n\tds_read_b128 %0, %1\n\ts_waitcnt lgkmcnt(0)" : "=&v"(ov) : "v"(ob + 16u * lane) : "memory");
        *(v4u*)((bf16*)(F.ws + WS_PA) + (size_t)m * 3072 + PW + (kvh * 4) * HD + 8 * lane) = ov;
        if (has_next) {
#pragma unroll
            for (int ks = 0; ks < 4; ++ks) q8[ks] = q_to_fp8(qn[ks]); }
    }
    AT_WAITV(0);
}
__device__ __forceinline__ void p5_attention(Frame& F) {
    const int gw = F.vcu * NWAVES + F.wave, NGW = F.G * NWAVES;
    LAS unsigned char* wl = F.lds + F.wave * AT_WAVE_LDS;
    const int per = (NB * NKV * SEQ + NGW - 1) / NGW;
    const int i0 = gw * per, i1 = (i0 + per) < NB * NKV * SEQ ? (i0 + per) : NB * NKV * SEQ;
    const int n = i1 > i0 ? i1 - i0 : 0;
    const bool streamable = (SEQ % per) == 0;
    const int step = streamable ? n : 1;
#pragma unroll 1
    for (int rep2 = 0; rep2 < PROBE_STREAM_REPS; ++rep2)
#pragma unroll 1
    for (int q = i0; q < i0 + n + 1; q += step) {
        if (q < i0 + n) attn_stream(F, ((q >> 12) >> 2) * SEQ + (q & (SEQ - 1)), (q >> 12) & 3, step, wl, false);
        else for (int idx = gw; idx < TS * NKV; idx += NGW) attn_stream(F, TP + (idx >> 2), idx & 3, 1, wl, true);
        if (q >= i0 + n) break; }
}

constexpr int NPHASE = 13;
__global__ void __launch_bounds__(NWAVES * 64, 2) fwd(Args args) {
    extern __shared__ __attribute__((aligned(16))) unsigned char lds[];
    Frame F;
    F.lds = (LAS unsigned char*)lds;
    F.tid = threadIdx.x; F.lane = F.tid & 63; F.wave = __builtin_amdgcn_readfirstlane(F.tid >> 6);
    F.G = gridDim.x; { const int bx = blockIdx.x; F.vcu = (F.G % 8 == 0) ? (bx % 8) * (F.G / 8) + bx / 8 : bx; }
    F.xp = args.in[0]; F.xs = args.in[1]; F.cache_k = args.in[2]; F.cache_v = args.in[3]; F.cache_ik = args.in[4]; F.state_pool = args.in[5];
    F.cp = args.in[7]; F.cs = args.in[8]; F.w_ada = args.in[9]; F.b_ada = args.in[10]; F.g1 = args.in[11]; F.w_in = args.in[12]; F.w_grp = args.in[13]; F.pool_scale = args.in[14];
    F.w_up_pool = args.in[15]; F.w_up_attn = args.in[16]; F.w_out = args.in[17]; F.g2 = args.in[18]; F.w_ffn_in = args.in[19]; F.w_ffn_out = args.in[20]; F.g_final = args.in[21];
    F.page_table = args.page_table; F.out = args.out; F.ws = args.ws;
    volatile LAS unsigned* MISC = (volatile LAS unsigned*)(F.lds + MISC_OFF);
    for (int u = F.tid; u < (LDS_BYTES - MISC_OFF) / 4; u += NWAVES * 64) MISC[u] = 0u;
    __syncthreads();
    unsigned* ctl = (unsigned*)(F.ws + WS_CTL);
    XcdBarrier bar; bar.bar = ctl + CW_BAR; bar.x = 0; bar.st = nullptr;
    if (!MK_MULTI) bar = xcd_barrier_post(ctl + CW_BAR, MISC + 8, F.tid == 0);
    const int lo = args.ph_lo, hi = args.ph_hi;
#ifndef PH_MASK
#define PH_MASK 0x1fff
#endif

#ifndef DUP_MASK
#define DUP_MASK 0
#endif
#define IN(k) (((PH_MASK >> (k)) & 1) && lo <= (k) && (k) < hi)
#define REP(k) for (int rep_ = 0; rep_ < (((DUP_MASK >> (k)) & 1) ? 2 : 1); ++rep_)
#define FRESH() do { int l_ = fresh_lane(); asm volatile("" : "+v"(l_)); F.lane = l_; F.tid = F.wave * 64 + l_; } while (0)
#define SEAM(k) do { if (IN(k) && IN((k) + 1)) { FRESH(); xcd_barrier(bar, F.tid == 0); } FRESH(); } while (0)
    const int gw = F.vcu * NWAVES + F.wave, NGW = F.G * NWAVES;
    float* MODS = (float*)(F.ws + WS_MODS); bf16* U = (bf16*)(F.ws + WS_U); float* H = (float*)(F.ws + WS_H);

    if (IN(0)) REP(0) { p0_prologue(F); } SEAM(0);
    if (IN(1)) REP(1) { p1_adaln(F); } SEAM(1);
    if (IN(2)) REP(2) {
        f32x4 cur[8], nx[8];
        if (gw < MR) row_load(cur, xrow_of(F, gw), F.lane);
        for (int m = gw; m < MR; m += NGW) { const bool more = m + NGW < MR;
            if (more) row_load(nx, xrow_of(F, m + NGW), F.lane);
            const float* md = MODS + (size_t)bidx_of(m) * NADA; row_store_mod(cur, row_rstd(cur), F.g1, md, md + D, U + (size_t)m * D, F.lane);
            if (more) {
#pragma unroll
                for (int j = 0; j < 8; ++j) cur[j] = nx[j]; } }
    } SEAM(2);
    if (IN(3)) REP(3) {
        pg8::Gemm g{U, (const bf16*)(F.ws + WS_W1T)}; pg8::StaticOrder S; S.init(MR, N1, F.G, (int)blockIdx.x);
        EpiIn E{0, F.out, (float*)(F.ws + WS_PIN), (bf16*)(F.ws + WS_Q), (bf16*)(F.ws + WS_KB), (bf16*)(F.ws + WS_VB), (bf16*)(F.ws + WS_QI), (bf16*)(F.ws + WS_GA), (bf16*)(F.ws + WS_GB), (bf16*)(F.ws + WS_KI), (float*)(F.ws + WS_WI), F.ws + WS_K8, F.ws + WS_V8};
        pg8::gemm_phase<EpiIn, pg8::Shape<D, D, D, 0>>(F.lds, g, S, E, F.wave, F.lane);
    } SEAM(3);
    if (IN(4)) REP(4) { p3_pool_d(F); FRESH(); p3_indexer(F); } SEAM(4);
    if (IN(5)) REP(5) {
        pg8::Gemm g{(const bf16*)(F.ws + WS_DG), (const bf16*)(F.ws + WS_WGT)}; pg8::StaticOrder S; S.init(MR, PW, F.G, (int)blockIdx.x);
        EpiPool E{0, (bf16*)(F.ws + WS_PA), F.pool_scale};
        pg8::gemm_phase<EpiPool, pg8::Shape<PG, PG, PG, (size_t)MR * PG * 2>>(F.lds, g, S, E, F.wave, F.lane);
        FRESH(); p4_topk(F);
    } SEAM(5);
    if (IN(6)) REP(6) { p5_attention(F); } SEAM(6);
    float* SLAB_A = (float*)(F.ws + WS_SCP); float* SLAB_B = (float*)(F.ws + WS_SCP + 64 * MiB);
    if (IN(7)) REP(7) {
        pg8::StaticOrder S; S.init(TP, D, F.G, (int)blockIdx.x);
        { pg8::Gemm g{(const bf16*)(F.ws + WS_PA), (const bf16*)(F.ws + WS_WUPT)};
          EpiMixFused E{0, (const bf16*)(F.ws + WS_GA), (const bf16*)(F.ws + WS_GB), (bf16*)(F.ws + WS_MIX)};
          pg8::gemm_phase<EpiMixFused, pg8::Shape<3072, 3072, 3072, 0>>(F.lds, g, S, E, F.wave, F.lane); }
        { pg8::Gemm g{(const bf16*)(F.ws + WS_PA), (const bf16*)(F.ws + WS_WUPT)}; pg8::SplitOrder SS{TP / 256, TS / 256, D / 256, 12, F.G, (int)blockIdx.x};
          EpiSlab<true> E{0, SLAB_A, (const bf16*)(F.ws + WS_GA), (const bf16*)(F.ws + WS_GB), 4};
          pg8::gemm_phase<EpiSlab<true>, pg8::Shape<256, 3072, 3072, 0>, pg8::SplitOrder>(F.lds, g, SS, E, F.wave, F.lane); }
    } SEAM(7);
    if (IN(8)) REP(8) {
        for (int i = gw * 64 + F.lane; i < TS * D / 4; i += NGW * 64) { f32x4 a = (f32x4){0.f, 0.f, 0.f, 0.f};
#pragma unroll
            for (int sidx = 0; sidx < 12; ++sidx) a += *(const f32x4*)(SLAB_A + (size_t)sidx * TS * D + (size_t)i * 4);
            v2u w; w.x = cvt_pk_bf16(a.x, a.y); w.y = cvt_pk_bf16(a.z, a.w); *(v2u*)((bf16*)(F.ws + WS_MIX) + (size_t)TP * D + (size_t)i * 4) = w; }
        { pg8::Gemm g{(const bf16*)(F.ws + WS_MIX), (const bf16*)(F.ws + WS_WOUTT)}; pg8::StaticOrder S; S.init(TP, D, F.G, (int)blockIdx.x);
          EpiRes E{0, F.xp, F.xs, H, MODS, 2 * D};
          pg8::gemm_phase<EpiRes, pg8::Shape<D, D, D, 0>>(F.lds, g, S, E, F.wave, F.lane); }
        if (!MK_MULTI) { FRESH(); xcd_barrier(bar, F.tid == 0); FRESH(); }
        { pg8::Gemm g{(const bf16*)(F.ws + WS_MIX), (const bf16*)(F.ws + WS_WOUTT)}; pg8::SplitOrder SS{TP / 256, TS / 256, D / 256, 8, F.G, (int)blockIdx.x};
          EpiSlab<false> E{0, SLAB_B, nullptr, nullptr, 0};
          pg8::gemm_phase<EpiSlab<false>, pg8::Shape<256, D, D, 0>, pg8::SplitOrder>(F.lds, g, SS, E, F.wave, F.lane); }
    } SEAM(8);
    if (IN(9)) REP(9) {
        f32x4 cur[8], nx[8];
        if (gw < TP) row_load(cur, H + (size_t)gw * D, F.lane);
        { LAS float* red = (LAS float*)F.lds; int par = 0;
          for (int r = F.vcu; r < TS; r += F.G, par ^= 1) { const int m = TP + r; const float* md = MODS + (size_t)bidx_of(m) * NADA; float rstd;
            const f32x4 v = coop_row<8>(F, F.xs + (size_t)r * D, SLAB_B + (size_t)r * D, md + 2 * D, red + 8 * par, rstd);
            const int c = 256 * F.wave + 4 * F.lane; *(f32x4*)(H + (size_t)m * D + c) = v;
            const f32x4 gg = *(const f32x4*)(F.g2 + c), sh = *(const f32x4*)(md + 3 * D + c), sc = *(const f32x4*)(md + 4 * D + c);
            const f32x4 o = (v * rstd * gg) * (sc + 1.0f) + sh;
            v2u w; w.x = cvt_pk_bf16(o.x, o.y); w.y = cvt_pk_bf16(o.z, o.w); *(v2u*)(U + (size_t)m * D + c) = w; } }
        for (int m = gw; m < TP; m += NGW) { const bool more = m + NGW < TP;
            if (more) row_load(nx, H + (size_t)(m + NGW) * D, F.lane);
            const float* md = MODS + (size_t)bidx_of(m) * NADA; row_store_mod(cur, row_rstd(cur), F.g2, md + 3 * D, md + 4 * D, U + (size_t)m * D, F.lane);
            if (more) {
#pragma unroll
                for (int j = 0; j < 8; ++j) cur[j] = nx[j]; } }
        __syncthreads();
    } SEAM(9);
    if (IN(10)) REP(10) {
        pg8::Gemm g{U, (const bf16*)(F.ws + WS_WFIT)}; pg8::StaticOrder S; S.init(MR, 2 * DFF, F.G, (int)blockIdx.x);
        EpiFfn E{0, (bf16*)(F.ws + WS_ACT)};
        pg8::gemm_phase<EpiFfn, pg8::Shape<D, D, D, 0>>(F.lds, g, S, E, F.wave, F.lane);
    } SEAM(10);
    if (IN(11)) {
        { pg8::Gemm g{(const bf16*)(F.ws + WS_ACT), (const bf16*)(F.ws + WS_WFOT)}; pg8::StaticOrder S; S.init(TP, D, F.G, (int)blockIdx.x);
          EpiRes E{0, H, H + (size_t)TP * D, H, MODS, 5 * D};
          pg8::gemm_phase<EpiRes, pg8::Shape<DFF, DFF, DFF, 0>>(F.lds, g, S, E, F.wave, F.lane); }
        { pg8::Gemm g{(const bf16*)(F.ws + WS_ACT), (const bf16*)(F.ws + WS_WFOT)}; pg8::SplitOrder SS{TP / 256, TS / 256, D / 256, 11, F.G, (int)blockIdx.x};
          EpiSlab<false> E{0, SLAB_A, nullptr, nullptr, 0};
          pg8::gemm_phase<EpiSlab<false>, pg8::Shape<512, DFF, DFF, 0>, pg8::SplitOrder>(F.lds, g, SS, E, F.wave, F.lane); }
    } SEAM(11);
    if (IN(12)) REP(12) {
        f32x4 cur[8], nx[8];
        if (gw < TP) row_load(cur, H + (size_t)gw * D, F.lane);
        { LAS float* red = (LAS float*)F.lds; int par = 0;
          for (int r = F.vcu; r < TS; r += F.G, par ^= 1) { const int m = TP + r; float rstd;
            const f32x4 v = coop_row<11>(F, H + (size_t)m * D, SLAB_A + (size_t)r * D, MODS + (size_t)bidx_of(m) * NADA + 5 * D, red + 8 * par, rstd);
            const int c = 256 * F.wave + 4 * F.lane; *(f32x4*)(F.out + OUT_Y + (size_t)m * D + c) = v * rstd * *(const f32x4*)(F.g_final + c); } }
        for (int m = gw; m < TP; m += NGW) { const bool more = m + NGW < TP;
            if (more) row_load(nx, H + (size_t)(m + NGW) * D, F.lane);
            row_store_final(cur, row_rstd(cur), F.g_final, F.out + OUT_Y + (size_t)m * D, F.lane);
            if (more) {
#pragma unroll
                for (int j = 0; j < 8; ++j) cur[j] = nx[j]; } }
    }
#undef IN
#undef SEAM
}

extern "C" void kernel_launch(void* const* d_in, const int* in_sizes, int n_in, void* d_out, int out_size, void* d_ws, size_t ws_size, hipStream_t stream) {
    static int grid = 0;
    if (grid == 0) {
        if (n_in != 22 || (size_t)out_size != OUT_END || ws_size < WS_END) { fprintf(stderr, "kernel_launch: unexpected shapes (n_in %d, out %d, ws %zu, need %zu)\n", n_in, out_size, ws_size, (size_t)WS_END); grid = -1; return; }
        int dev = 0, cus = 0, per_cu = 0;
        if (hipGetDevice(&dev) != hipSuccess || hipDeviceGetAttribute(&cus, hipDeviceAttributeMultiprocessorCount, dev) != hipSuccess) { grid = -1; return; }
        if (hipFuncSetAttribute((const void*)fwd, hipFuncAttributeMaxDynamicSharedMemorySize, LDS_BYTES) != hipSuccess) { fprintf(stderr, "kernel_launch: hipFuncSetAttribute failed\n"); grid = -1; return; }
        if (hipOccupancyMaxActiveBlocksPerMultiprocessor(&per_cu, (const void*)fwd, NWAVES * 64, LDS_BYTES) != hipSuccess || per_cu < 1) fprintf(stderr, "kernel_launch: occupancy query says %d\n", per_cu);
        (void)hipGetLastError();
        grid = cus;
    }
    if (grid < 0) return;
    (void)hipMemsetAsync((char*)d_ws + WS_CTL, 0, CTL_ZERO_BYTES, stream);
    Args a{};
    for (int i = 0; i < 22; ++i) a.in[i] = (const float*)d_in[i];
    a.page_table = (const int*)d_in[6]; a.out = (float*)d_out; a.ws = (unsigned char*)d_ws;
#if MK_MULTI
    for (int p = 0; p < NPHASE; ++p) { a.ph_lo = p; a.ph_hi = p + 1; hipLaunchKernelGGL(fwd, dim3(grid), dim3(NWAVES * 64), LDS_BYTES, stream, a); }
#else
    a.ph_lo = 0; a.ph_hi = NPHASE; hipLaunchKernelGGL(fwd, dim3(grid), dim3(NWAVES * 64), LDS_BYTES, stream, a);
#endif
    const hipError_t le = hipPeekAtLastError();
    if (le != hipSuccess) fprintf(stderr, "kernel_launch: launch failed: %s\n", hipGetErrorName(le));
}
```

Baseline: 1.643 ms.

## Replace split-K sample GEMMs with direct tiles, store residual in bf16, deepen prefetch

Several unrelated changes land together. The sample-row out-projection and up-projection GEMMs no longer write split-K slab partials and reduce them in a later pass. They now use a dedicated per-wave K-split GEMM that reduces in LDS and applies the mix or residual epilogue directly. The post-attention residual is stored as bf16 instead of fp32 to cut traffic in the following norm and FFN phases, which adds precision loss. The adaLN weight prefetch is deepened to three stages, modulation rows use contiguous chunks with cached modulation vectors, page-table reads move to scalar loads, nontemporal loads are added, and the topk comparison is simplified.

```diff
diff --git a/kernel.hip b/kernel.hip
--- a/kernel.hip
+++ b/kernel.hip
@@ -366,30 +366,31 @@
 #pragma unroll
         for (int rt = 0; rt < 9; ++rt) acc[rt] = (f32x4){0.f, 0.f, 0.f, 0.f};
         const float* wp = F.w_ada + (size_t)(8 * g) * NADA + n0 + r16;
-        float xw[4][2][8]; v4u scr[3];
-#pragma unroll
-        for (int b = 0; b < 2; ++b)
+        float xw[4][2][8]; v4u scr[2][3];
+#pragma unroll
+        for (int b = 0; b < 3; ++b)
 #pragma unroll
             for (int ks = 0; ks < 2; ++ks)
 #pragma unroll
                 for (int j = 0; j < 8; ++j) xw[b][ks][j] = __builtin_nontemporal_load(wp + (size_t)(64 * (c0 + b) + 32 * ks + j) * NADA);
         __syncthreads();
 #pragma unroll
-        for (int p = 0; p < 3; ++p) { const int i = tid + 512 * p; if (i < 144 * 8) *(LAS v4u*)(scb + (i >> 3) * ADA_LD + (i & 7) * 8) = *(const v4u*)(SC + (size_t)(i >> 3) * D + 64 * c0 + (i & 7) * 8); }
+        for (int p = 0; p < 3; ++p) { const int i = tid + 512 * p; if (i < 144 * 8) { *(LAS v4u*)(scb + (i >> 3) * ADA_LD + (i & 7) * 8) = *(const v4u*)(SC + (size_t)(i >> 3) * D + 64 * c0 + (i & 7) * 8);
+            scr[1][p] = *(const v4u*)(SC + (size_t)(i >> 3) * D + 64 * (c0 + 1) + (i & 7) * 8); } }
         __syncthreads();
 #pragma unroll 1
         for (int c = c0; c < cend; c += 4) {
 #pragma unroll
             for (int h4 = 0; h4 < 4; ++h4) {
-                const int cc = c + h4, cur = h4, n2 = (h4 + 2) & 3, lcur = h4 & 1, lnxt = lcur ^ 1; const bool more = cc + 1 < cend, more2 = cc + 2 < cend;
+                const int cc = c + h4, cur = h4, n3 = (h4 + 3) & 3, lcur = h4 & 1, lnxt = lcur ^ 1; const bool more = cc + 1 < cend, more2 = cc + 2 < cend, more3 = cc + 3 < cend;
+                if (more3) {
+#pragma unroll
+                    for (int ks = 0; ks < 2; ++ks)
+#pragma unroll
+                        for (int j = 0; j < 8; ++j) xw[n3][ks][j] = __builtin_nontemporal_load(wp + (size_t)(64 * (cc + 3) + 32 * ks + j) * NADA); }
                 if (more2) {
 #pragma unroll
-                    for (int ks = 0; ks < 2; ++ks)
-#pragma unroll
-                        for (int j = 0; j < 8; ++j) xw[n2][ks][j] = __builtin_nontemporal_load(wp + (size_t)(64 * (cc + 2) + 32 * ks + j) * NADA); }
-                if (more) {
-#pragma unroll
-                    for (int p = 0; p < 3; ++p) { const int i = tid + 512 * p; if (i < 144 * 8) scr[p] = *(const v4u*)(SC + (size_t)(i >> 3) * D + 64 * (cc + 1) + (i & 7) * 8); } }
+                    for (int p = 0; p < 3; ++p) { const int i = tid + 512 * p; if (i < 144 * 8) scr[h4 & 1][p] = *(const v4u*)(SC + (size_t)(i >> 3) * D + 64 * (cc + 2) + (i & 7) * 8); } }
                 const LAS bf16* sb = scb + lcur * 144 * ADA_LD + r16 * ADA_LD + 8 * g;
 #pragma unroll
                 for (int ks = 0; ks < 2; ++ks) { const float* x = xw[cur][ks];
@@ -399,19 +400,24 @@
                     for (int rt = 0; rt < 9; ++rt) { const bf16x8 af = *(const LAS bf16x8*)(sb + rt * 16 * ADA_LD + 32 * ks); acc[rt] = __builtin_amdgcn_mfma_f32_16x16x32_bf16(af, bfrag, acc[rt], 0, 0, 0); } }
                 if (more) {
 #pragma unroll
-                    for (int p = 0; p < 3; ++p) { const int i = tid + 512 * p; if (i < 144 * 8) *(LAS v4u*)(scb + lnxt * 144 * ADA_LD + (i >> 3) * ADA_LD + (i & 7) * 8) = scr[p]; } }
+                    for (int p = 0; p < 3; ++p) { const int i = tid + 512 * p; if (i < 144 * 8) *(LAS v4u*)(scb + lnxt * 144 * ADA_LD + (i >> 3) * ADA_LD + (i & 7) * 8) = scr[(h4 + 1) & 1][p]; } }
                 __syncthreads();
             }
         }
-        const float bias = kh == 0 ? F.b_ada[n0 + r16] : 0.f;
+        int le = fresh_lane(); asm volatile("" : "+v"(le));
+        const int r16e = le & 15, ge = le >> 4;
+        const float bias = kh == 0 ? F.b_ada[n0 + r16e] : 0.f;
 #pragma unroll
         for (int rt = 0; rt < 9; ++rt)
 #pragma unroll
-            for (int i = 0; i < 4; ++i) { const int row = 16 * rt + 4 * g + i; if (row < NCOND) (void)__hip_atomic_fetch_add(MODS + (size_t)row * NADA + n0 + r16, acc[rt][i] + bias, __ATOMIC_RELAXED, __HIP_MEMORY_SCOPE_AGENT); }
+            for (int i = 0; i < 4; ++i) { const int row = 16 * rt + 4 * ge + i; if (row < NCOND) (void)__hip_atomic_fetch_add(MODS + (size_t)row * NADA + n0 + r16e, acc[rt][i] + bias, __ATOMIC_RELAXED, __HIP_MEMORY_SCOPE_AGENT); }
     }
     __syncthreads();
 }
 
+__device__ __forceinline__ f32x4 ld_bf16x4(const bf16* p) { const v2u w = *(const v2u*)p;
+    return (f32x4){__builtin_bit_cast(float, w.x << 16), __builtin_bit_cast(float, w.x & 0xffff0000u), __builtin_bit_cast(float, w.y << 16), __builtin_bit_cast(float, w.y & 0xffff0000u)}; }
+__device__ __forceinline__ void st_bf16x4(bf16* p, const f32x4 a) { v2u w; w.x = cvt_pk_bf16(a[0], a[1]); w.y = cvt_pk_bf16(a[2], a[3]); *(v2u*)p = w; }
 __device__ __forceinline__ float wave_sum(float v) {
 #pragma unroll
     for (int o = 1; o < 64; o <<= 1) v += __shfl_xor(v, o);
@@ -452,7 +458,7 @@
 
 __device__ __forceinline__ void row_load(f32x4 (&v)[8], const float* xrow, int lane) {
 #pragma unroll
-    for (int j = 0; j < 8; ++j) v[j] = *(const f32x4*)(xrow + 4 * lane + 256 * j);
+    for (int j = 0; j < 8; ++j) v[j] = __builtin_nontemporal_load((const f32x4*)(xrow + 4 * lane + 256 * j));
 }
 __device__ __forceinline__ float row_rstd(const f32x4 (&v)[8]) {
     float ss = 0.f;
@@ -471,13 +477,41 @@
 #pragma unroll
     for (int j = 0; j < 8; ++j) { const int c = 4 * lane + 256 * j; const f32x4 gg = *(const f32x4*)(g + c); *(f32x4*)(orow + c) = v[j] * rstd * gg; }
 }
-template <int NSLAB>
-__device__ __forceinline__ f32x4 coop_row(const Frame& F, const float* xrow, const float* slab, const float* gate, LAS float* red, float& rstd) {
+__device__ __forceinline__ void mod_vec_load(f32x4 (&A)[8], f32x4 (&B)[8], const float* g, const float* shift, const float* scale, int lane) {
+#pragma unroll
+    for (int j = 0; j < 8; ++j) { const int c = 4 * lane + 256 * j; A[j] = *(const f32x4*)(g + c) * (*(const f32x4*)(scale + c) + 1.0f); B[j] = *(const f32x4*)(shift + c); }
+}
+__device__ __forceinline__ void row_store_ab(const f32x4 (&v)[8], float rstd, const f32x4 (&A)[8], const f32x4 (&B)[8], bf16* orow, int lane) {
+#pragma unroll
+    for (int j = 0; j < 8; ++j) { const int c = 4 * lane + 256 * j; const f32x4 o = (v[j] * rstd) * A[j] + B[j];
+        v2u w; w.x = cvt_pk_bf16(o.x, o.y); w.y = cvt_pk_bf16(o.z, o.w); *(v2u*)(orow + c) = w; }
+}
+__device__ __forceinline__ void row_load16(f32x4 (&v)[8], const bf16* xrow, int lane) {
+#pragma unroll
+    for (int j = 0; j < 8; ++j) { const v2u w = __builtin_nontemporal_load((const v2u*)(xrow + 4 * lane + 256 * j));
+        v[j] = (f32x4){__builtin_bit_cast(float, w.x << 16), __builtin_bit_cast(float, w.x & 0xffff0000u), __builtin_bit_cast(float, w.y << 16), __builtin_bit_cast(float, w.y & 0xffff0000u)}; }
+}
+template <bool SRC16>
+__device__ __forceinline__ void mod_rows(const Frame& F, const void* src_, int r0, int r1, int row_base, const float* g, int moff, bf16* U, int lane) {
+    const float* MODS = (const float*)(F.ws + WS_MODS); const float* src = (const float*)src_; const bf16* src16 = (const bf16*)src_;
+    if (r0 >= r1) return;
+    f32x4 b0[8], b1[8], b2[8], A[8], B[8]; int cb = -1;
+#define MR_LOAD(BUF, rr) do { if (SRC16) row_load16(BUF, src16 + (size_t)(rr) * D, lane); else row_load(BUF, src + (size_t)(rr) * D, lane); } while (0)
+#define MR_STEP(C, L, rr) do { if ((rr) < r1) { if ((rr) + 2 < r1) MR_LOAD(L, (rr) + 2); \
+        const int b = bidx_of(row_base + (rr)); if (b != cb) { const float* md = MODS + (size_t)b * NADA + moff; mod_vec_load(A, B, g, md, md + D, lane); cb = b; } \
+        row_store_ab(C, row_rstd(C), A, B, U + (size_t)(row_base + (rr)) * D, lane); } } while (0)
+    MR_LOAD(b0, r0); if (r0 + 1 < r1) MR_LOAD(b1, r0 + 1);
+    for (int r = r0; r < r1; r += 3) { MR_STEP(b0, b2, r); MR_STEP(b1, b0, r + 1); MR_STEP(b2, b1, r + 2); }
+#undef MR_LOAD
+#undef MR_STEP
+}
+template <int NSLAB, bool X16>
+__device__ __forceinline__ f32x4 coop_row(const Frame& F, const void* xrow_, const float* slab, const float* gate, LAS float* red, float& rstd) {
     const int c = 256 * F.wave + 4 * F.lane;
     f32x4 a = (f32x4){0.f, 0.f, 0.f, 0.f};
 #pragma unroll
     for (int sidx = 0; sidx < NSLAB; ++sidx) a += *(const f32x4*)(slab + (size_t)sidx * TS * D + c);
-    const f32x4 v = *(const f32x4*)(xrow + c) + *(const f32x4*)(gate + c) * a;
+    const f32x4 v = (X16 ? ld_bf16x4((const bf16*)xrow_ + c) : *(const f32x4*)((const float*)xrow_ + c)) + *(const f32x4*)(gate + c) * a;
     const float ss = wave_sum((v.x * v.x + v.y * v.y) + (v.z * v.z + v.w * v.w));
     if (F.lane == 0) red[F.wave] = ss;
     __syncthreads();
@@ -589,9 +623,9 @@
                 if (m & 1) asm volatile("" ::: "memory"); }
     }
 };
-struct EpiRes {
+template <bool BASE16, bool OUT16> struct EpiRes {
     static constexpr bool PERM = false, HAS_MID = false; int mid_t;
-    const float *base_p, *base_s; float* o; const float* mods; int moff;
+    const float *base_p, *base_s; float* o; const float* mods; int moff; const bf16* base16; bf16* o16;
     __device__ __forceinline__ void mid(pg8::f32x4 (&)[2][2][4][2], const pg8::Unit&, int, int, int, int) const {}
     __device__ __forceinline__ void operator()(const pg8::f32x4 (&acc)[2][2][4][2], const pg8::Unit& u, int wr, int wc, int fr, int fq) const {
         const int row0 = u.pm * 256 + wr * 64 + fr, c0 = u.pn * 256 + wc * 32 + 4 * fq;
@@ -600,10 +634,13 @@
 #pragma unroll
             for (int m = 0; m < 4; ++m) { const int r = row0 + ai * 128 + m * 16;
                 const float* bp = (r < TP ? base_p + (size_t)r * D : base_s + (size_t)(r - TP) * D) + c0; const float* mp = mods + (size_t)bidx_of(r) * NADA + moff + c0; float* op = o + (size_t)r * D + c0;
+                const bf16* bp16 = base16 + (size_t)r * D + c0; bf16* op16 = o16 + (size_t)r * D + c0;
 #pragma unroll
                 for (int bj = 0; bj < 2; ++bj)
 #pragma unroll
-                    for (int n = 0; n < 2; ++n) { const int co = bj * 128 + n * 16; *(f32x4*)(op + co) = *(const f32x4*)(bp + co) + *(const f32x4*)(mp + co) * acc[ai][bj][m][n]; }
+                    for (int n = 0; n < 2; ++n) { const int co = bj * 128 + n * 16;
+                        const f32x4 b = BASE16 ? ld_bf16x4(bp16 + co) : *(const f32x4*)(bp + co); const f32x4 v = b + *(const f32x4*)(mp + co) * acc[ai][bj][m][n];
+                        if (OUT16) st_bf16x4(op16 + co, v); else *(f32x4*)(op + co) = v; }
                 if (m & 1) asm volatile("" ::: "memory"); }
     }
 };
@@ -643,6 +680,73 @@
                 st_bf16x8(act + (size_t)r * DFF + c0, o0, o1); }
     }
 };
+
+constexpr int SG_LD = 65, SG_WAVE = 64 * SG_LD;
+template <class EpiS>
+__device__ __forceinline__ void sample_gemm(Frame& F, const bf16* A, int lda, const bf16* Bt, int ldb, int s0, int ns, const EpiS& E) {
+    const int lane = F.lane, r16 = lane & 15, g = lane >> 4;
+    LAS float* P = (LAS float*)F.lds;
+    for (int tile = F.vcu; tile < (TS / 64) * (D / 64); tile += F.G) {
+        const int rb = tile & 7, cb = tile >> 3;
+        const bf16* ap = A + (size_t)(64 * rb + r16) * lda + 64 * s0 + 16 * g;
+        const bf16* bp = Bt + (size_t)(64 * cb + r16) * ldb + 64 * s0 + 16 * g;
+        f32x4 acc[4][4];
+#pragma unroll
+        for (int rt = 0; rt < 4; ++rt)
+#pragma unroll
+            for (int ct = 0; ct < 4; ++ct) acc[rt][ct] = (f32x4){0.f, 0.f, 0.f, 0.f};
+        bf16x8 a[4][2], b[4][2], an[4][2], bn[4][2];
+#pragma unroll
+        for (int t = 0; t < 4; ++t)
+#pragma unroll
+            for (int h = 0; h < 2; ++h) { a[t][h] = *(const bf16x8*)(ap + (size_t)(16 * t) * lda + 8 * h); b[t][h] = *(const bf16x8*)(bp + (size_t)(16 * t) * ldb + 8 * h); }
+#pragma unroll 1
+        for (int st = 0; st < ns; ++st) {
+            const bool more = st + 1 < ns;
+            if (more) {
+#pragma unroll
+                for (int t = 0; t < 4; ++t)
+#pragma unroll
+                    for (int h = 0; h < 2; ++h) { an[t][h] = *(const bf16x8*)(ap + (size_t)(16 * t) * lda + 64 * (st + 1) + 8 * h); bn[t][h] = *(const bf16x8*)(bp + (size_t)(16 * t) * ldb + 64 * (st + 1) + 8 * h); } }
+#pragma unroll
+            for (int h = 0; h < 2; ++h)
+#pragma unroll
+                for (int rt = 0; rt < 4; ++rt)
+#pragma unroll
+                    for (int ct = 0; ct < 4; ++ct) acc[rt][ct] = __builtin_amdgcn_mfma_f32_16x16x32_bf16(a[rt][h], b[ct][h], acc[rt][ct], 0, 0, 0);
+            if (more) {
+#pragma unroll
+                for (int t = 0; t < 4; ++t)
+#pragma unroll
+                    for (int h = 0; h < 2; ++h) { a[t][h] = an[t][h]; b[t][h] = bn[t][h]; } }
+        }
+        __syncthreads();
+#pragma unroll
+        for (int rt = 0; rt < 4; ++rt)
+#pragma unroll
+            for (int ct = 0; ct < 4; ++ct)
+#pragma unroll
+                for (int i = 0; i < 4; ++i) P[F.wave * SG_WAVE + (16 * rt + 4 * g + i) * SG_LD + 16 * ct + r16] = acc[rt][ct][i];
+        __syncthreads();
+        E(P, 64 * rb + (F.tid >> 3), 64 * cb + 8 * (F.tid & 7), (F.tid >> 3) * SG_LD + 8 * (F.tid & 7));
+    }
+    __syncthreads();
+}
+__device__ __forceinline__ void sg_sum(const LAS float* P, int o, int w0, int w1, f32x4& v0, f32x4& v1) {
+    v0 = (f32x4){0.f, 0.f, 0.f, 0.f}; v1 = v0;
+    for (int w = w0; w < w1; ++w) { const LAS float* p = P + w * SG_WAVE + o;
+        v0 += (f32x4){p[0], p[1], p[2], p[3]}; v1 += (f32x4){p[4], p[5], p[6], p[7]}; }
+}
+struct SgMix { const bf16 *ga, *gb; bf16* mix;
+    __device__ __forceinline__ void operator()(const LAS float* P, int r, int c, int o) const {
+        f32x4 p0, p1, q0, q1; sg_sum(P, o, 0, 2, p0, p1); sg_sum(P, o, 2, NWAVES, q0, q1);
+        const size_t ro = (size_t)(TP + r) * D + c; f32x4 a0, a1, b0, b1; ld_bf16x8(ga + ro, a0, a1); ld_bf16x8(gb + ro, b0, b1);
+        st_bf16x8(mix + ro, p0 * a0 + q0 * b0, p1 * a1 + q1 * b1); } };
+struct SgRes { const float* base; bf16* h16; const float* mods; int moff;
+    __device__ __forceinline__ void operator()(const LAS float* P, int r, int c, int o) const {
+        f32x4 v0, v1; sg_sum(P, o, 0, NWAVES, v0, v1);
+        const float* bp = base + (size_t)r * D + c; const float* mp = mods + (size_t)bidx_of(TP + r) * NADA + moff + c;
+        st_bf16x8(h16 + (size_t)(TP + r) * D + c, *(const f32x4*)bp + *(const f32x4*)mp * v0, *(const f32x4*)(bp + 4) + *(const f32x4*)(mp + 4) * v1); } };
 
 template <int G>
 __device__ __forceinline__ void pool_d_block(const float* PIN, bf16* DG, int b, int t0, int lane) {
@@ -793,7 +897,7 @@
             e[i] = half ? r1 : r0; }
 #pragma unroll
         for (int i = 0; i < 16; ++i) {
-            if (e[i] < NEWFLAG) { const size_t ro = ((size_t)e[i] * NKV + kvh) * HD + d0; xk[i] = *(const f32x4*)(F.cache_k + ro); xv[i] = *(const f32x4*)(F.cache_v + ro); }
+            if (e[i] < NEWFLAG) { const size_t ro = ((size_t)e[i] * NKV + kvh) * HD + d0; xk[i] = __builtin_nontemporal_load((const f32x4*)(F.cache_k + ro)); xv[i] = __builtin_nontemporal_load((const f32x4*)(F.cache_v + ro)); }
             else { const size_t ro = (size_t)(TP + 4 * nseq + (e[i] & 3u)) * KVW + kvh * HD + d0; const v2u a = *(const v2u*)(KB + ro), b = *(const v2u*)(VB + ro);
                 xk[i] = (f32x4){__builtin_bit_cast(float, a.x << 16), __builtin_bit_cast(float, a.x & 0xffff0000u), __builtin_bit_cast(float, a.y << 16), __builtin_bit_cast(float, a.y & 0xffff0000u)};
                 xv[i] = (f32x4){__builtin_bit_cast(float, b.x << 16), __builtin_bit_cast(float, b.x & 0xffff0000u), __builtin_bit_cast(float, b.y << 16), __builtin_bit_cast(float, b.y & 0xffff0000u)}; } }
@@ -890,14 +994,18 @@
         }
         int base = 0;
         const int n0 = smp ? (m - TP) >> 2 : 0;
-        unsigned ptv = 0u; if (smp && lane < NPG) ptv = (unsigned)F.page_table[n0 * NPG + lane];
+        typedef int i32x16 __attribute__((ext_vector_type(16)));
+        i32x16 pgv = (i32x16)(0);
+        if (smp) { const int* ptb = F.page_table + n0 * NPG; asm volatile("s_load_dwordx16 %0, %1, 0x0\n\ts_waitcnt lgkmcnt(0)" : "=s"(pgv) : "s"(ptb) : "memory"); }
+        float taux = tau;
+        if (!exact) { const unsigned tb = __builtin_bit_cast(unsigned, tau); taux = (tau == 0.f) ? __builtin_bit_cast(float, 1u) : __builtin_bit_cast(float, tau > 0.f ? tb + 1u : tb - 1u); }
 #pragma unroll
         for (int blk = 0; blk < 4; ++blk) if (blk * 16 < nreg) {
 #pragma unroll
-            for (int i = 0; i < 16; ++i) { const int ii = blk * 16 + i; const bool s_ = exact ? v[ii] >= tau : v[ii] > tau;
+            for (int i = 0; i < 16; ++i) { const int ii = blk * 16 + i; const bool s_ = v[ii] >= taux;
                 const unsigned long long mk = __ballot(s_); const int pos = base + __builtin_amdgcn_mbcnt_hi((unsigned)(mk >> 32), __builtin_amdgcn_mbcnt_lo((unsigned)mk, 0u));
                 if (s_) { const int s = ii * 64 + lane; unsigned e = (unsigned)s;
-                    if (smp) e = s < PAST ? (unsigned)__builtin_amdgcn_readlane((int)ptv, (ii >> 1) & 15) * PAGE + (s & 127) : NEWFLAG + (unsigned)(s - PAST);
+                    if (smp) e = ii < PAST / 64 ? (unsigned)pgv[(ii >> 1) & 15] * PAGE + (s & 127) : NEWFLAG + (unsigned)(s - PAST);
                     sel[pos] = e; }
                 base += __popcll(mk); } }
         if (!exact) {
@@ -907,7 +1015,7 @@
                 for (int i = 0; i < 16; ++i) { const int ii = blk * 16 + i; const bool s_ = v[ii] == tau;
                     const unsigned long long mk = __ballot(s_); const int pos = base + __builtin_amdgcn_mbcnt_hi((unsigned)(mk >> 32), __builtin_amdgcn_mbcnt_lo((unsigned)mk, 0u));
                     if (s_ && pos < TOPK) { const int s = ii * 64 + lane; unsigned e = (unsigned)s;
-                        if (smp) e = s < PAST ? (unsigned)__builtin_amdgcn_readlane((int)ptv, (ii >> 1) & 15) * PAGE + (s & 127) : NEWFLAG + (unsigned)(s - PAST);
+                        if (smp) e = ii < PAST / 64 ? (unsigned)pgv[(ii >> 1) & 15] * PAGE + (s & 127) : NEWFLAG + (unsigned)(s - PAST);
                         sel[pos] = e; }
                     base += __popcll(mk); } }
         }
@@ -925,6 +1033,24 @@
                             : "=&v"(e0), "=&v"(e1), "=&v"(e2), "=&v"(e3) : "v"(a0) : "memory");
     else       asm volatile("ds_read_u16 %0, %4\n\tds_read_u16 %1, %4 offset:8\n\tds_read_u16 %2, %4 offset:16\n\tds_read_u16 %3, %4 offset:24\n\ts_waitcnt lgkmcnt(0)"
                             : "=&v"(e0), "=&v"(e1), "=&v"(e2), "=&v"(e3) : "v"(a0) : "memory");
+    const unsigned e[4] = {e0, e1, e2, e3};
+#pragma unroll
+    for (int i = 0; i < 4; ++i) {
+        const unsigned ch = p8 ^ ((4u * (unsigned)i + (q >> 1)) & 7u);
+        const char* src = (j < 8 ? kb : vb) + (e[i] * rstride + 16u * ch);
+        __builtin_amdgcn_global_load_lds((const unsigned*)src, (LAS unsigned*)(ringp + (j & 3) * 4096 + i * 1024), 16, 0, 0);
+    }
+}
+__device__ __forceinline__ void at_idx_issue(unsigned ilb, int j, int lane, unsigned& e0, unsigned& e1, unsigned& e2, unsigned& e3) {
+    const unsigned q = (unsigned)lane >> 3;
+    unsigned a0 = ilb + 2u * (j < 8 ? (unsigned)(32 * j) + q : (unsigned)((2 * (j - 8) + (int)(q >> 2)) * 16) + (q & 3u)); asm volatile("" : "+v"(a0));
+    if (j < 8) asm volatile("ds_read_u16 %0, %4\n\tds_read_u16 %1, %4 offset:16\n\tds_read_u16 %2, %4 offset:32\n\tds_read_u16 %3, %4 offset:48"
+                            : "=&v"(e0), "=&v"(e1), "=&v"(e2), "=&v"(e3) : "v"(a0) : "memory");
+    else       asm volatile("ds_read_u16 %0, %4\n\tds_read_u16 %1, %4 offset:8\n\tds_read_u16 %2, %4 offset:16\n\tds_read_u16 %3, %4 offset:24"
+                            : "=&v"(e0), "=&v"(e1), "=&v"(e2), "=&v"(e3) : "v"(a0) : "memory");
+}
+__device__ __forceinline__ void at_dma(const char* kb, const char* vb, unsigned rstride, LAS unsigned char* ringp, int j, int lane, unsigned e0, unsigned e1, unsigned e2, unsigned e3) {
+    const unsigned q = (unsigned)lane >> 3, p8 = (unsigned)lane & 7u;
     const unsigned e[4] = {e0, e1, e2, e3};
 #pragma unroll
     for (int i = 0; i < 4; ++i) {
@@ -976,12 +1102,15 @@
             if (j == 14) { if (has_next) AT_WAITV(8); else AT_WAITV(4); }
             else if (j == 15) { if (has_next) AT_WAITV(8); else AT_WAITV(0); }
             else AT_WAITV(8);
+            unsigned e0 = 0u, e1 = 0u, e2 = 0u, e3 = 0u;
+            if (j + 3 < 16) at_idx_issue(ilb, j + 3, lane, e0, e1, e2, e3);
+            else if (has_next) at_idx_issue(iln, j + 3 - 16, lane, e0, e1, e2, e3);
             if (j < 8) {
 #pragma unroll
                 for (int sub = 0; sub < 2; ++sub) {
                     unsigned ab = kl + (unsigned)(j & 3) * 4096u + 2048u * sub; asm volatile("" : "+v"(ab));
                     v4u a0, a1;
-                    asm volatile("ds_read_b128 %0, %2\n\tds_read_b128 %1, %3\n\ts_waitcnt lgkmcnt(0)" : "=&v"(a0), "=&v"(a1) : "v"(ab), "v"(ab ^ 16u) : "memory");
+                    asm volatile("ds_read_b128 %0, %6\n\tds_read_b128 %1, %7\n\ts_waitcnt lgkmcnt(0)" : "=&v"(a0), "=&v"(a1), "+v"(e0), "+v"(e1), "+v"(e2), "+v"(e3) : "v"(ab), "v"(ab ^ 16u) : "memory");
                     f32x4 c = (f32x4){0.f, 0.f, 0.f, 0.f};
                     c = __builtin_amdgcn_mfma_f32_16x16x32_fp8_fp8((long)(((unsigned long long)a0.y << 32) | a0.x), q8[0], c, 0, 0, 0);
                     c = __builtin_amdgcn_mfma_f32_16x16x32_fp8_fp8((long)(((unsigned long long)a0.w << 32) | a0.z), q8[1], c, 0, 0, 0);
@@ -1021,6 +1150,7 @@
                              : "=&v"(b[0]), "=&v"(b[1]), "=&v"(b[2]), "=&v"(b[3]), "=&v"(b[4]), "=&v"(b[5]), "=&v"(b[6]), "=&v"(b[7])
                              : "v"(vtb + 16u * (0u ^ vx)), "v"(vtb + 16u * (1u ^ vx)), "v"(vtb + 16u * (2u ^ vx)), "v"(vtb + 16u * (3u ^ vx)),
                                "v"(vtb + 16u * (4u ^ vx)), "v"(vtb + 16u * (5u ^ vx)), "v"(vtb + 16u * (6u ^ vx)), "v"(vtb + 16u * (7u ^ vx)) : "memory");
+                asm volatile("" : "+v"(e0), "+v"(e1), "+v"(e2), "+v"(e3));
 #pragma unroll
                 for (int c = 0; c < 8; ++c) O[c] = __builtin_amdgcn_mfma_f32_16x16x32_fp8_fp8(pf, (long)(((unsigned long long)b[c].y << 32) | b[c].x), O[c], 0, 0, 0);
             }
@@ -1034,8 +1164,8 @@
                 v2u pk; pk.x = (seln.x & 0xffffu) | (seln.y << 16); pk.y = (seln.z & 0xffffu) | (seln.w << 16);
                 asm volatile("ds_write_b64 %0, %1\n\ts_waitcnt lgkmcnt(0)" :: "v"(iln + 8u * lane), "v"(pk) : "memory");
             }
-            if (j + 3 < 16) at_issue_tile(kb, vb, rstride, ilb, ringp, j + 3, lane);
-            else if (has_next) at_issue_tile(kb, vb, rstride, iln, ringp, j + 3 - 16, lane);
+            if (j + 3 < 16) at_dma(kb, vb, rstride, ringp, j + 3, lane, e0, e1, e2, e3);
+            else if (has_next) at_dma(kb, vb, rstride, ringp, j + 3 - 16, lane, e0, e1, e2, e3);
         }
         float inv[4];
 #pragma unroll
@@ -1105,18 +1235,14 @@
 #define SEAM(k) do { if (IN(k) && IN((k) + 1)) { FRESH(); xcd_barrier(bar, F.tid == 0); } FRESH(); } while (0)
     const int gw = F.vcu * NWAVES + F.wave, NGW = F.G * NWAVES;
     float* MODS = (float*)(F.ws + WS_MODS); bf16* U = (bf16*)(F.ws + WS_U); float* H = (float*)(F.ws + WS_H);
+    bf16* HB = (bf16*)(F.ws + WS_Q);
 
     if (IN(0)) REP(0) { p0_prologue(F); } SEAM(0);
     if (IN(1)) REP(1) { p1_adaln(F); } SEAM(1);
     if (IN(2)) REP(2) {
-        f32x4 cur[8], nx[8];
-        if (gw < MR) row_load(cur, xrow_of(F, gw), F.lane);
-        for (int m = gw; m < MR; m += NGW) { const bool more = m + NGW < MR;
-            if (more) row_load(nx, xrow_of(F, m + NGW), F.lane);
-            const float* md = MODS + (size_t)bidx_of(m) * NADA; row_store_mod(cur, row_rstd(cur), F.g1, md, md + D, U + (size_t)m * D, F.lane);
-            if (more) {
-#pragma unroll
-                for (int j = 0; j < 8; ++j) cur[j] = nx[j]; } }
+        const int chunk = (TP + NGW - 1) / NGW, r0 = gw * chunk, r1 = r0 + chunk < TP ? r0 + chunk : TP;
+        mod_rows<false>(F, F.xp, r0, r1, 0, F.g1, 0, U, F.lane);
+        { const int sch = (TS + NGW - 1) / NGW, s0 = gw * sch, s1 = s0 + sch < TS ? s0 + sch : TS; mod_rows<false>(F, F.xs, s0, s1, TP, F.g1, 0, U, F.lane); }
     } SEAM(2);
     if (IN(3)) REP(3) {
         pg8::Gemm g{U, (const bf16*)(F.ws + WS_W1T)}; pg8::StaticOrder S; S.init(MR, N1, F.G, (int)blockIdx.x);
@@ -1131,46 +1257,27 @@
         FRESH(); p4_topk(F);
     } SEAM(5);
     if (IN(6)) REP(6) { p5_attention(F); } SEAM(6);
-    float* SLAB_A = (float*)(F.ws + WS_SCP); float* SLAB_B = (float*)(F.ws + WS_SCP + 64 * MiB);
+    float* SLAB_A = (float*)(F.ws + WS_SCP);
     if (IN(7)) REP(7) {
         pg8::StaticOrder S; S.init(TP, D, F.G, (int)blockIdx.x);
         { pg8::Gemm g{(const bf16*)(F.ws + WS_PA), (const bf16*)(F.ws + WS_WUPT)};
           EpiMixFused E{0, (const bf16*)(F.ws + WS_GA), (const bf16*)(F.ws + WS_GB), (bf16*)(F.ws + WS_MIX)};
           pg8::gemm_phase<EpiMixFused, pg8::Shape<3072, 3072, 3072, 0>>(F.lds, g, S, E, F.wave, F.lane); }
-        { pg8::Gemm g{(const bf16*)(F.ws + WS_PA), (const bf16*)(F.ws + WS_WUPT)}; pg8::SplitOrder SS{TP / 256, TS / 256, D / 256, 12, F.G, (int)blockIdx.x};
-          EpiSlab<true> E{0, SLAB_A, (const bf16*)(F.ws + WS_GA), (const bf16*)(F.ws + WS_GB), 4};
-          pg8::gemm_phase<EpiSlab<true>, pg8::Shape<256, 3072, 3072, 0>, pg8::SplitOrder>(F.lds, g, SS, E, F.wave, F.lane); }
+        { FRESH();
+          const int w = F.wave, s0 = w < 2 ? 8 * w : (w < 4 ? 16 + 6 * (w - 2) : 28 + 5 * (w - 4)), ns = w < 2 ? 8 : (w < 4 ? 6 : 5);
+          SgMix E{(const bf16*)(F.ws + WS_GA), (const bf16*)(F.ws + WS_GB), (bf16*)(F.ws + WS_MIX)};
+          sample_gemm(F, (const bf16*)(F.ws + WS_PA) + (size_t)TP * 3072, 3072, (const bf16*)(F.ws + WS_WUPT), 3072, s0, ns, E); }
     } SEAM(7);
     if (IN(8)) REP(8) {
-        for (int i = gw * 64 + F.lane; i < TS * D / 4; i += NGW * 64) { f32x4 a = (f32x4){0.f, 0.f, 0.f, 0.f};
-#pragma unroll
-            for (int sidx = 0; sidx < 12; ++sidx) a += *(const f32x4*)(SLAB_A + (size_t)sidx * TS * D + (size_t)i * 4);
-            v2u w; w.x = cvt_pk_bf16(a.x, a.y); w.y = cvt_pk_bf16(a.z, a.w); *(v2u*)((bf16*)(F.ws + WS_MIX) + (size_t)TP * D + (size_t)i * 4) = w; }
         { pg8::Gemm g{(const bf16*)(F.ws + WS_MIX), (const bf16*)(F.ws + WS_WOUTT)}; pg8::StaticOrder S; S.init(TP, D, F.G, (int)blockIdx.x);
-          EpiRes E{0, F.xp, F.xs, H, MODS, 2 * D};
-          pg8::gemm_phase<EpiRes, pg8::Shape<D, D, D, 0>>(F.lds, g, S, E, F.wave, F.lane); }
-        if (!MK_MULTI) { FRESH(); xcd_barrier(bar, F.tid == 0); FRESH(); }
-        { pg8::Gemm g{(const bf16*)(F.ws + WS_MIX), (const bf16*)(F.ws + WS_WOUTT)}; pg8::SplitOrder SS{TP / 256, TS / 256, D / 256, 8, F.G, (int)blockIdx.x};
-          EpiSlab<false> E{0, SLAB_B, nullptr, nullptr, 0};
-          pg8::gemm_phase<EpiSlab<false>, pg8::Shape<256, D, D, 0>, pg8::SplitOrder>(F.lds, g, SS, E, F.wave, F.lane); }
+          EpiRes<false, true> E{0, F.xp, F.xs, H, MODS, 2 * D, HB, HB};
+          pg8::gemm_phase<EpiRes<false, true>, pg8::Shape<D, D, D, 0>>(F.lds, g, S, E, F.wave, F.lane); }
+        { FRESH(); SgRes E{F.xs, HB, MODS, 2 * D};
+          sample_gemm(F, (const bf16*)(F.ws + WS_MIX) + (size_t)TP * D, D, (const bf16*)(F.ws + WS_WOUTT), D, F.wave * (D / 64 / NWAVES), D / 64 / NWAVES, E); }
     } SEAM(8);
     if (IN(9)) REP(9) {
-        f32x4 cur[8], nx[8];
-        if (gw < TP) row_load(cur, H + (size_t)gw * D, F.lane);
-        { LAS float* red = (LAS float*)F.lds; int par = 0;
-          for (int r = F.vcu; r < TS; r += F.G, par ^= 1) { const int m = TP + r; const float* md = MODS + (size_t)bidx_of(m) * NADA; float rstd;
-            const f32x4 v = coop_row<8>(F, F.xs + (size_t)r * D, SLAB_B + (size_t)r * D, md + 2 * D, red + 8 * par, rstd);
-            const int c = 256 * F.wave + 4 * F.lane; *(f32x4*)(H + (size_t)m * D + c) = v;
-            const f32x4 gg = *(const f32x4*)(F.g2 + c), sh = *(const f32x4*)(md + 3 * D + c), sc = *(const f32x4*)(md + 4 * D + c);
-            const f32x4 o = (v * rstd * gg) * (sc + 1.0f) + sh;
-            v2u w; w.x = cvt_pk_bf16(o.x, o.y); w.y = cvt_pk_bf16(o.z, o.w); *(v2u*)(U + (size_t)m * D + c) = w; } }
-        for (int m = gw; m < TP; m += NGW) { const bool more = m + NGW < TP;
-            if (more) row_load(nx, H + (size_t)(m + NGW) * D, F.lane);
-            const float* md = MODS + (size_t)bidx_of(m) * NADA; row_store_mod(cur, row_rstd(cur), F.g2, md + 3 * D, md + 4 * D, U + (size_t)m * D, F.lane);
-            if (more) {
-#pragma unroll
-                for (int j = 0; j < 8; ++j) cur[j] = nx[j]; } }
-        __syncthreads();
+        { const int sch = (TS + NGW - 1) / NGW, s0 = gw * sch, s1 = s0 + sch < TS ? s0 + sch : TS; mod_rows<true>(F, HB + (size_t)TP * D, s0, s1, TP, F.g2, 3 * D, U, F.lane); }
+        { const int chunk = (TP + NGW - 1) / NGW, r0 = gw * chunk, r1 = r0 + chunk < TP ? r0 + chunk : TP; mod_rows<true>(F, HB, r0, r1, 0, F.g2, 3 * D, U, F.lane); }
     } SEAM(9);
     if (IN(10)) REP(10) {
         pg8::Gemm g{U, (const bf16*)(F.ws + WS_WFIT)}; pg8::StaticOrder S; S.init(MR, 2 * DFF, F.G, (int)blockIdx.x);
@@ -1179,25 +1286,30 @@
     } SEAM(10);
     if (IN(11)) {
         { pg8::Gemm g{(const bf16*)(F.ws + WS_ACT), (const bf16*)(F.ws + WS_WFOT)}; pg8::StaticOrder S; S.init(TP, D, F.G, (int)blockIdx.x);
-          EpiRes E{0, H, H + (size_t)TP * D, H, MODS, 5 * D};
-          pg8::gemm_phase<EpiRes, pg8::Shape<DFF, DFF, DFF, 0>>(F.lds, g, S, E, F.wave, F.lane); }
+          EpiRes<true, false> E{0, H, H + (size_t)TP * D, H, MODS, 5 * D, HB, HB};
+          pg8::gemm_phase<EpiRes<true, false>, pg8::Shape<DFF, DFF, DFF, 0>>(F.lds, g, S, E, F.wave, F.lane); }
         { pg8::Gemm g{(const bf16*)(F.ws + WS_ACT), (const bf16*)(F.ws + WS_WFOT)}; pg8::SplitOrder SS{TP / 256, TS / 256, D / 256, 11, F.G, (int)blockIdx.x};
           EpiSlab<false> E{0, SLAB_A, nullptr, nullptr, 0};
           pg8::gemm_phase<EpiSlab<false>, pg8::Shape<512, DFF, DFF, 0>, pg8::SplitOrder>(F.lds, g, SS, E, F.wave, F.lane); }
     } SEAM(11);
     if (IN(12)) REP(12) {
-        f32x4 cur[8], nx[8];
-        if (gw < TP) row_load(cur, H + (size_t)gw * D, F.lane);
         { LAS float* red = (LAS float*)F.lds; int par = 0;
           for (int r = F.vcu; r < TS; r += F.G, par ^= 1) { const int m = TP + r; float rstd;
-            const f32x4 v = coop_row<11>(F, H + (size_t)m * D, SLAB_A + (size_t)r * D, MODS + (size_t)bidx_of(m) * NADA + 5 * D, red + 8 * par, rstd);
+            const f32x4 v = coop_row<11, true>(F, HB + (size_t)m * D, SLAB_A + (size_t)r * D, MODS + (size_t)bidx_of(m) * NADA + 5 * D, red + 8 * par, rstd);
             const int c = 256 * F.wave + 4 * F.lane; *(f32x4*)(F.out + OUT_Y + (size_t)m * D + c) = v * rstd * *(const f32x4*)(F.g_final + c); } }
-        for (int m = gw; m < TP; m += NGW) { const bool more = m + NGW < TP;
-            if (more) row_load(nx, H + (size_t)(m + NGW) * D, F.lane);
-            row_store_final(cur, row_rstd(cur), F.g_final, F.out + OUT_Y + (size_t)m * D, F.lane);
-            if (more) {
-#pragma unroll
-                for (int j = 0; j < 8; ++j) cur[j] = nx[j]; } }
+        { const int chunk = (TP + NGW - 1) / NGW, r0 = gw * chunk, r1 = r0 + chunk < TP ? r0 + chunk : TP;
+          if (r0 < r1) { f32x4 cur[8], nx[8], Gf[8];
+            row_load(cur, H + (size_t)r0 * D, F.lane);
+#pragma unroll
+            for (int j = 0; j < 8; ++j) Gf[j] = *(const f32x4*)(F.g_final + 4 * F.lane + 256 * j);
+            for (int r = r0; r < r1; ++r) { const bool more = r + 1 < r1;
+                if (more) row_load(nx, H + (size_t)(r + 1) * D, F.lane);
+                const float rstd = row_rstd(cur); float* orow = F.out + OUT_Y + (size_t)r * D;
+#pragma unroll
+                for (int j = 0; j < 8; ++j) *(f32x4*)(orow + 4 * F.lane + 256 * j) = cur[j] * rstd * Gf[j];
+                if (more) {
+#pragma unroll
+                    for (int j = 0; j < 8; ++j) cur[j] = nx[j]; } } } }
     }
 #undef IN
 #undef SEAM
```

After: 1.568 ms, median of 2. 4.6% less time.
